# Optimization experiments

Measured on AMD Instinct MI355X. Metric: run time of the kernel, lower is better.

The kernel has to match this reference:

```python
"""Hybrid bidirectional encoder trunk (DEPTH layers) applied to two request groups with shared weights.

Per layer:
  h = RMSNorm(x)
  one combined input projection h @ w_in -> [NA q,k,v | retention q,k,v,g | branch gate logits A,R]
  branch A: 2-D neighbourhood attention on the 64-wide token grid (8x16 clamped window, learned 2-D relative bias)
  branch R: bidirectional multi-scale retention (chunkwise recurrent, one scan per direction, per-head GroupNorm, swish gate)
  each branch projected to D_MODEL, merged by per-channel sigmoid gates from h, then one output projection; residual add
  h = RMSNorm(x); gated MLP with centred depthwise conv (width 3) between up-projection and activation; residual add
Final RMSNorm.

Inputs : x_prompt (BATCH, SEQ, D_MODEL), x_sample (DEC_BATCH, DEC_SEQ, D_MODEL), weights stacked over DEPTH.
Outputs: (y_prompt (BATCH, SEQ, D_MODEL), y_sample (DEC_BATCH, DEC_SEQ, D_MODEL)).
"""
import jax, jax.numpy as jnp
from jax import lax
import numpy as np

D_MODEL = 1024
BATCH = 16
SEQ = 4096
DEPTH = 4
DEC_BATCH = 1
DEC_SEQ = 16384

GRID_W = 64
NA_HEADS = 8
NA_HEAD_DIM = 64
NA_WIDTH = NA_HEADS * NA_HEAD_DIM
NA_WH = 8
NA_WW = 16
RET_HEADS = 4
RET_QK_DIM = 128
RET_V_DIM = 256
RET_QK_WIDTH = RET_HEADS * RET_QK_DIM
RET_V_WIDTH = RET_HEADS * RET_V_DIM
RET_CHUNK = 128
ROPE_BASE = 10000.0
D_FF = 2816
CONV_WIDTH = 3
EPS = 1e-6
SPLIT_SIZES = (NA_WIDTH, NA_WIDTH, NA_WIDTH,
               RET_QK_WIDTH, RET_QK_WIDTH, RET_V_WIDTH, RET_V_WIDTH,
               D_MODEL, D_MODEL)
D_IN = sum(SPLIT_SIZES)


def rms_norm(x, g):
    xf = x.astype(jnp.float32)
    y = xf * lax.rsqrt(jnp.mean(xf * xf, axis=-1, keepdims=True) + EPS)
    return (y * g.astype(jnp.float32)).astype(x.dtype)


def rope_tables(seq_len):
    inv_freq = ROPE_BASE ** (-jnp.arange(0, RET_QK_DIM, 2, dtype=jnp.float32) / RET_QK_DIM)
    ang = jnp.arange(seq_len, dtype=jnp.float32)[:, None] * inv_freq[None, :]
    return jnp.cos(ang)[:, None, :], jnp.sin(ang)[:, None, :]


def apply_rope(x, cos, sin):
    x1, x2 = jnp.split(x, 2, axis=-1)
    return jnp.concatenate([x1 * cos - x2 * sin, x1 * sin + x2 * cos], axis=-1)


def neighborhood_attention(q, k, v, rel_bias):
    """q,k,v: (B, S, H, dh); rel_bias: (H, 2*NA_WH-1, 2*NA_WW-1). Returns (B, S, H*dh)."""
    B, S, H, dh = q.shape
    rows = S // GRID_W
    wh = min(NA_WH, rows)
    scale = dh ** -0.5
    q = q.reshape(B, rows, GRID_W, H, dh)
    k = k.reshape(B, rows, GRID_W, H, dh)
    v = v.reshape(B, rows, GRID_W, H, dh)
    col = np.arange(GRID_W)
    col_start = np.clip(col - NA_WW // 2, 0, GRID_W - NA_WW)
    col_idx = col_start[:, None] + np.arange(NA_WW)[None, :]
    col_bias_idx = (col_idx - col[:, None]) + (NA_WW - 1)

    def one_row(r):
        rs = jnp.clip(r - wh // 2, 0, rows - wh)
        q_r = lax.dynamic_index_in_dim(q, r, axis=1, keepdims=False)
        k_band = lax.dynamic_slice_in_dim(k, rs, wh, axis=1)
        v_band = lax.dynamic_slice_in_dim(v, rs, wh, axis=1)
        k_win = k_band[:, :, col_idx]
        v_win = v_band[:, :, col_idx]
        s = jnp.einsum('bqhd,bwqchd->bhqwc', q_r, k_win).astype(jnp.float32) * scale
        row_bias_idx = (rs + jnp.arange(wh) - r) + (NA_WH - 1)
        bias = rel_bias[:, row_bias_idx[:, None, None], col_bias_idx[None, :, :]]
        s = s + jnp.transpose(bias, (0, 2, 1, 3)).astype(jnp.float32)[None]
        p = jax.nn.softmax(s.reshape(B, H, GRID_W, wh * NA_WW), axis=-1)
        p = p.reshape(B, H, GRID_W, wh, NA_WW).astype(v.dtype)
        return jnp.einsum('bhqwc,bwqchd->bqhd', p, v_win)

    out = lax.map(one_row, jnp.arange(rows))
    return jnp.transpose(out, (1, 0, 2, 3, 4)).reshape(B, S, H * dh)


def retention_scan(q, k, v, log_gamma, inclusive):
    """Chunkwise recurrent retention, one direction.
    q,k: (B,H,S,dk), v: (B,H,S,dv) float32; log_gamma: (H,). Returns (B,H,S,dv)."""
    B, H, S, dk = q.shape
    dv = v.shape[-1]
    C = RET_CHUNK
    N = S // C
    qc = jnp.transpose(q.reshape(B, H, N, C, dk), (2, 0, 1, 3, 4))
    kc = jnp.transpose(k.reshape(B, H, N, C, dk), (2, 0, 1, 3, 4))
    vc = jnp.transpose(v.reshape(B, H, N, C, dv), (2, 0, 1, 3, 4))
    idx = jnp.arange(C, dtype=jnp.float32)
    diff = idx[:, None] - idx[None, :]
    mask = diff >= 0 if inclusive else diff > 0
    lg = log_gamma[:, None, None]
    d_intra = jnp.where(mask[None], jnp.exp(jnp.maximum(diff, 0.0)[None] * lg), 0.0)
    q_decay = jnp.exp((idx + 1.0)[None, :] * log_gamma[:, None])[None, :, :, None]
    k_decay = jnp.exp((C - 1.0 - idx)[None, :] * log_gamma[:, None])[None, :, :, None]
    chunk_decay = jnp.exp(C * log_gamma)[None, :, None, None]

    def step(state, inp):
        q_i, k_i, v_i = inp
        intra = jnp.einsum('bhid,bhjd->bhij', q_i, k_i) * d_intra[None]
        o = jnp.einsum('bhij,bhjv->bhiv', intra, v_i) + \
            jnp.einsum('bhid,bhdv->bhiv', q_i * q_decay, state)
        state = state * chunk_decay + jnp.einsum('bhjd,bhjv->bhdv', k_i * k_decay, v_i)
        return state, o

    state0 = jnp.zeros((B, H, dk, dv), jnp.float32)
    _, o = lax.scan(step, state0, (qc, kc, vc))
    return jnp.transpose(o, (1, 2, 0, 3, 4)).reshape(B, H, S, dv)


def bidirectional_retention(q, k, v, lg_fwd, lg_bwd):
    """q,k: (B,S,H,dk), v: (B,S,H,dv) float32 -> (B,H,S,dv).
    Decay matrix: gamma_f^(n-m) for m<=n, gamma_b^(m-n) for m>n."""
    q = jnp.transpose(q, (0, 2, 1, 3))
    k = jnp.transpose(k, (0, 2, 1, 3))
    v = jnp.transpose(v, (0, 2, 1, 3))
    fwd = retention_scan(q, k, v, lg_fwd, True)
    bwd = retention_scan(q[:, :, ::-1], k[:, :, ::-1], v[:, :, ::-1], lg_bwd, False)[:, :, ::-1]
    return fwd + bwd


def head_group_norm(o, g):
    mu = jnp.mean(o, axis=-1, keepdims=True)
    var = jnp.mean(jnp.square(o - mu), axis=-1, keepdims=True)
    y = (o - mu) * lax.rsqrt(var + EPS)
    B, H, S, dv = o.shape
    y = jnp.transpose(y, (0, 2, 1, 3)).reshape(B, S, H * dv)
    return y * g.astype(jnp.float32)


def centred_depthwise_conv(u, w):
    up = jnp.pad(u, ((0, 0), (1, 1), (0, 0)))
    return up[:, :-2] * w[0] + up[:, 1:-1] * w[1] + up[:, 2:] * w[2]


def trunk(x, norm_mix_g, w_in, na_rel_bias, ret_decay_fwd, ret_decay_bwd, ret_norm_g,
          w_branch_attn, w_branch_ret, w_out, norm_ffn_g, w_up, ffn_conv_w, w_down, norm_final_g):
    B, S, _ = x.shape
    cos, sin = rope_tables(S)
    split_at = np.cumsum(SPLIT_SIZES)[:-1].tolist()
    for l in range(DEPTH):
        h = rms_norm(x, norm_mix_g[l])
        proj = h @ w_in[l]
        na_q, na_k, na_v, r_q, r_k, r_v, r_g, gate_a, gate_r = jnp.split(proj, split_at, axis=-1)
        a = neighborhood_attention(na_q.reshape(B, S, NA_HEADS, NA_HEAD_DIM),
                                   na_k.reshape(B, S, NA_HEADS, NA_HEAD_DIM),
                                   na_v.reshape(B, S, NA_HEADS, NA_HEAD_DIM),
                                   na_rel_bias[l])
        rq = apply_rope(r_q.astype(jnp.float32).reshape(B, S, RET_HEADS, RET_QK_DIM), cos, sin)
        rk = apply_rope(r_k.astype(jnp.float32).reshape(B, S, RET_HEADS, RET_QK_DIM), cos, sin) * (RET_QK_DIM ** -0.5)
        rv = r_v.astype(jnp.float32).reshape(B, S, RET_HEADS, RET_V_DIM)
        ro = bidirectional_retention(rq, rk, rv,
                                     jax.nn.log_sigmoid(ret_decay_fwd[l].astype(jnp.float32)),
                                     jax.nn.log_sigmoid(ret_decay_bwd[l].astype(jnp.float32)))
        ro = (jax.nn.silu(r_g.astype(jnp.float32)) * head_group_norm(ro, ret_norm_g[l])).astype(x.dtype)
        y_a = a @ w_branch_attn[l]
        y_r = ro @ w_branch_ret[l]
        mixed = jax.nn.sigmoid(gate_a) * y_a + jax.nn.sigmoid(gate_r) * y_r
        x = x + mixed @ w_out[l]
        h = rms_norm(x, norm_ffn_g[l])
        u = centred_depthwise_conv(h @ w_up[l], ffn_conv_w[l])
        gate, val = jnp.split(u, 2, axis=-1)
        x = x + (jax.nn.gelu(gate) * val) @ w_down[l]
    return rms_norm(x, norm_final_g)


def setup_inputs(seed: int = 0) -> dict:
    key = jax.random.key(seed)
    ks = jax.random.split(key, 16)
    f32 = jnp.float32

    def nrm(k, shape, scale):
        return jax.random.normal(k, shape, f32) * scale

    base_decay = jnp.log(2.0 ** (5.0 + jnp.arange(RET_HEADS, dtype=f32)) - 1.0)
    return {
        "x_prompt": nrm(ks[0], (BATCH, SEQ, D_MODEL), 1.0),
        "x_sample": nrm(ks[1], (DEC_BATCH, DEC_SEQ, D_MODEL), 1.0),
        "norm_mix_g": 1.0 + nrm(ks[2], (DEPTH, D_MODEL), 0.02),
        "w_in": nrm(ks[3], (DEPTH, D_MODEL, D_IN), D_MODEL ** -0.5),
        "na_rel_bias": nrm(ks[4], (DEPTH, NA_HEADS, 2 * NA_WH - 1, 2 * NA_WW - 1), 0.1),
        "ret_decay_fwd": base_decay[None, :] + nrm(ks[5], (DEPTH, RET_HEADS), 0.1),
        "ret_decay_bwd": base_decay[None, :] + nrm(ks[6], (DEPTH, RET_HEADS), 0.1),
        "ret_norm_g": 1.0 + nrm(ks[7], (DEPTH, RET_V_WIDTH), 0.02),
        "w_branch_attn": nrm(ks[8], (DEPTH, NA_WIDTH, D_MODEL), NA_WIDTH ** -0.5),
        "w_branch_ret": nrm(ks[9], (DEPTH, RET_V_WIDTH, D_MODEL), RET_V_WIDTH ** -0.5),
        "w_out": nrm(ks[10], (DEPTH, D_MODEL, D_MODEL), D_MODEL ** -0.5),
        "norm_ffn_g": 1.0 + nrm(ks[11], (DEPTH, D_MODEL), 0.02),
        "w_up": nrm(ks[12], (DEPTH, D_MODEL, 2 * D_FF), D_MODEL ** -0.5),
        "ffn_conv_w": nrm(ks[13], (DEPTH, CONV_WIDTH, 2 * D_FF), CONV_WIDTH ** -0.5),
        "w_down": nrm(ks[14], (DEPTH, D_FF, D_MODEL), D_FF ** -0.5),
        "norm_final_g": 1.0 + nrm(ks[15], (D_MODEL,), 0.02),
    }


def reference(x_prompt, x_sample, norm_mix_g, w_in, na_rel_bias, ret_decay_fwd, ret_decay_bwd,
              ret_norm_g, w_branch_attn, w_branch_ret, w_out, norm_ffn_g, w_up, ffn_conv_w,
              w_down, norm_final_g):
    y_prompt = trunk(x_prompt, norm_mix_g, w_in, na_rel_bias, ret_decay_fwd, ret_decay_bwd, ret_norm_g,
                     w_branch_attn, w_branch_ret, w_out, norm_ffn_g, w_up, ffn_conv_w, w_down, norm_final_g)
    y_sample = trunk(x_sample, norm_mix_g, w_in, na_rel_bias, ret_decay_fwd, ret_decay_bwd, ret_norm_g,
                     w_branch_attn, w_branch_ret, w_out, norm_ffn_g, w_up, ffn_conv_w, w_down, norm_final_g)
    return (y_prompt, y_sample)
```

## Files before the change

kernel.hip:

```cpp
#include <hip/hip_runtime.h>
#include <hip/hip_cooperative_groups.h>
#include <cstdio>
namespace cg = cooperative_groups;

#define LAS __attribute__((address_space(3)))
typedef unsigned short bf16_t;
typedef short bf16x8 __attribute__((ext_vector_type(8)));
typedef short bf16x4 __attribute__((ext_vector_type(4)));
typedef float f32x4 __attribute__((ext_vector_type(4)));
typedef float f32x16 __attribute__((ext_vector_type(16)));
typedef unsigned u32x4 __attribute__((ext_vector_type(4)));
typedef unsigned u32x2 __attribute__((ext_vector_type(2)));

constexpr int D = 1024, MG = 16384, NPROJ = 5120, NPT = 2048, DFF = 2816, DFF2 = 5632, DEPTH = 4, NGROUPS = 5, DIN = 6656;
constexpr float EPS = 1e-6f;
constexpr int NTHREADS = 512;
constexpr int LDS_BYTES = 131072 + 1024;

constexpr size_t WS_CTL = 0;
constexpr size_t WS_LG2 = 32768;
constexpr size_t WS_ROWSS1 = 262144;
constexpr size_t WS_ROWSS2 = WS_ROWSS1 + (size_t)MG * 16 * 4;
constexpr size_t WS_COSN = WS_ROWSS2 + (size_t)MG * 16 * 4;
constexpr size_t TAB_BYTES = (size_t)16384 * 64 * 4;
constexpr size_t WS_SINN = WS_COSN + TAB_BYTES;
constexpr size_t WS_COST = WS_SINN + TAB_BYTES;
constexpr size_t WS_SINT = WS_COST + TAB_BYTES;
constexpr size_t WS_W = WS_SINT + TAB_BYTES;
constexpr size_t W_IN_OFF = 0;
constexpr size_t W_A_OFF = W_IN_OFF + (size_t)7168 * 1024 * 2;
constexpr size_t W_R_OFF = W_A_OFF + (size_t)1024 * 512 * 2;
constexpr size_t W_O_OFF = W_R_OFF + (size_t)1024 * 1024 * 2;
constexpr size_t W_UP_OFF = W_O_OFF + (size_t)1024 * 1024 * 2;
constexpr size_t W_D_OFF = W_UP_OFF + (size_t)5632 * 1024 * 2;
constexpr size_t W_LAYER = W_D_OFF + (size_t)1024 * 2816 * 2;
constexpr size_t WS_XB = WS_W + W_LAYER * DEPTH;
constexpr size_t WS_PROJ = WS_XB + (size_t)MG * D * 2;
constexpr size_t WS_PROJT = WS_PROJ + (size_t)MG * NPROJ * 2;
constexpr size_t WS_A = WS_PROJT + (size_t)NPT * MG * 2;
constexpr size_t WS_RO = WS_A + (size_t)MG * 512 * 2;
constexpr size_t WS_TMP = WS_RO + (size_t)MG * D * 2;
constexpr size_t WS_MIXED = WS_TMP + (size_t)MG * D * 2;
constexpr size_t WS_STLOC = WS_MIXED + (size_t)MG * D * 2;
constexpr size_t WS_ST = WS_STLOC + (size_t)128 * 4 * 2 * 32768 * 4;
constexpr size_t WS_END = WS_ST + (size_t)128 * 4 * 2 * 32768 * 2;
static_assert((size_t)MG * DFF2 * 2 <= (size_t)MG * NPROJ * 2 + (size_t)NPT * MG * 2, "u must fit over proj+projT");
static_assert((size_t)MG * DFF * 2 <= (size_t)128 * 4 * 2 * 32768 * 4, "act must fit over STloc");
static_assert(WS_END <= ((size_t)1 << 30), "workspace over 1 GiB");

struct Params {
    const float* x_prompt; const float* x_sample; const float* norm_mix_g; const float* w_in; const float* na_rel_bias;
    const float* dec_f; const float* dec_b; const float* ret_norm_g; const float* w_ba; const float* w_br; const float* w_out;
    const float* norm_ffn_g; const float* w_up; const float* conv_w; const float* w_down; const float* norm_final_g;
    float* out; unsigned char* ws;
};

typedef __bf16 bf16v2_t __attribute__((ext_vector_type(2)));
typedef float f32v2_t __attribute__((ext_vector_type(2)));
__device__ __forceinline__ unsigned cvt_pk_bf16(float lo, float hi) { const f32v2_t v = {lo, hi}; const bf16v2_t r = __builtin_convertvector(v, bf16v2_t); return __builtin_bit_cast(unsigned, r); }
__device__ __forceinline__ float bf_lo(unsigned w) { return __uint_as_float(w << 16); }
__device__ __forceinline__ float bf_hi(unsigned w) { return __uint_as_float(w & 0xffff0000u); }
__device__ __forceinline__ float bf2f(bf16_t b) { return __uint_as_float(((unsigned)b) << 16); }
__device__ __forceinline__ float sigmoidf_(float x) { return 1.0f / (1.0f + __expf(-x)); }
__device__ __forceinline__ void unpack8(const u32x4 w, float* f) { f[0] = bf_lo(w.x); f[1] = bf_hi(w.x); f[2] = bf_lo(w.y); f[3] = bf_hi(w.y); f[4] = bf_lo(w.z); f[5] = bf_hi(w.z); f[6] = bf_lo(w.w); f[7] = bf_hi(w.w); }
__device__ __forceinline__ u32x4 pack8(const float* f) { u32x4 w; w.x = cvt_pk_bf16(f[0], f[1]); w.y = cvt_pk_bf16(f[2], f[3]); w.z = cvt_pk_bf16(f[4], f[5]); w.w = cvt_pk_bf16(f[6], f[7]); return w; }
__device__ __forceinline__ f32x16 mfma32(bf16x8 a, bf16x8 b, f32x16 c) { return __builtin_amdgcn_mfma_f32_32x32x16_bf16(a, b, c, 0, 0, 0); }
__device__ __forceinline__ int otid() { int t = threadIdx.x; asm volatile("" : "+v"(t)); return t; }
__device__ __forceinline__ int ogrid() { int g = gridDim.x; asm volatile("" : "+s"(g)); return g; }
__device__ __forceinline__ f32x16 zero16() { return (f32x16){0.f, 0.f, 0.f, 0.f, 0.f, 0.f, 0.f, 0.f, 0.f, 0.f, 0.f, 0.f, 0.f, 0.f, 0.f, 0.f}; }
__device__ __forceinline__ float sum16(const float* p) { const f32x4 a = *(const f32x4*)p, b = *(const f32x4*)(p + 4), c = *(const f32x4*)(p + 8), d = *(const f32x4*)(p + 12); const f32x4 t = (a + b) + (c + d); return (t[0] + t[1]) + (t[2] + t[3]); }
__device__ __forceinline__ float shx(float v, int m, int lane) { return __int_as_float(__builtin_amdgcn_ds_bpermute((lane ^ m) << 2, __float_as_int(v))); }
__device__ __forceinline__ float wave_sum(float v, int lane) { v += shx(v, 32, lane); v += shx(v, 16, lane); v += shx(v, 8, lane); v += shx(v, 4, lane); v += shx(v, 2, lane); v += shx(v, 1, lane); return v; }

namespace pg8 {
constexpr int BM = 256, BK = 64, HALF = 128, HTB = HALF * BK * 2, STAGE_BYTES = 8 * HTB, NXCD = 8, WGM = 8;
__host__ __device__ __forceinline__ int lds_byte(int r, int c) { const int st = (r >> 4) * 2 + (c >> 5), rr = r & 15, cc = c & 31, ob = rr * 64 + cc * 2; return st * 1024 + (ob ^ (((ob >> 9) & 1) << 5)); }
__host__ __device__ __forceinline__ void stage_rc(int b, int& R, int& C) { const int st = b / 1024, sb = b % 1024, swz = sb ^ (((sb >> 9) & 1) << 5); R = (st >> 1) * 16 + swz / 64; C = (st & 1) * 32 + (swz % 64) / 2; }
__host__ __device__ __forceinline__ int perm32(int rho) { const int n = rho >> 4, i = rho & 15; return 8 * (i >> 2) + 4 * n + (i & 3); }
struct Unit { int pm, pn; };
struct Gemm { const bf16_t* A; const bf16_t* Bt; int M, N, K; };
struct StaticOrder {
    int nM, nN, nwg, G, c;
    __host__ __device__ void init(int M, int N, int G_, int c_) { nM = M / BM; nN = N / BM; nwg = nM * nN; G = G_; c = c_; }
    __host__ __device__ bool next(int i, Unit& u) const {
        const long L = (long)i * G + c; if (L >= nwg) return false;
        int wgid = (int)L; { const int q = nwg / NXCD, r = nwg % NXCD, xcd = wgid % NXCD, off = wgid / NXCD; wgid = (xcd < r ? xcd * (q + 1) : r * (q + 1) + (xcd - r) * q) + off; }
        const int nig = WGM * nN, gid = wgid / nig, fm = gid * WGM, gsz = (nM - fm) < WGM ? (nM - fm) : WGM;
        u.pm = fm + ((wgid % nig) % gsz); u.pn = (wgid % nig) / gsz; return true;
    }
    __device__ __forceinline__ void a_ready(const Unit&) const {}
    __device__ __forceinline__ void done(const Unit&) const {}
};

template <class Epi, class Sched>
__device__ __forceinline__ void gemm_phase(LAS unsigned char* lds, const Gemm g, const Sched& S, const Epi& E) {
    const int tid = otid(), wid = __builtin_amdgcn_readfirstlane(tid >> 6), lane = tid & 63, wr = wid >> 2, wc = wid & 3, fr = lane & 15, fq = lane >> 4;
    const int K = g.K, nt = K / BK;
    unsigned voffA[2], voffB[2];
#pragma unroll
    for (int i = 0; i < 2; ++i) { int R, C; stage_rc(tid * 16 + i * 8192, R, C); const int Rb = Epi::PERM ? ((R & ~31) + perm32(R & 31)) : R;
        voffA[i] = (unsigned)(R * K + C) * 2u; voffB[i] = (unsigned)(Rb * K + C) * 2u; }
    const size_t kstep = (size_t)(BK * 2);
    const size_t hstep = (size_t)HALF * K * 2;
    const size_t tstep = 2 * hstep;
    const unsigned ldsw = (unsigned)wid * 1024u;
    const int aoff = lds_byte(wr * 64 + fr, fq * 8), boff = lds_byte(wc * 32 + fr, fq * 8);
#define PG8_SA(b, h) (((b) * 2 + (h)) * HTB)
#define PG8_SB(b, h) ((4 + (b) * 2 + (h)) * HTB)
#define PG8_STAGE(bufoff, gbase, voff) do { _Pragma("unroll") for (int _i = 0; _i < 2; ++_i) \
        __builtin_amdgcn_global_load_lds((const unsigned*)((const char*)(gbase) + (voff)[_i]), (LAS unsigned*)(lds + (bufoff) + ldsw + _i * 8192), 16, 0, 0); } while (0)
#define PG8_LDA(dst, b, h) do { _Pragma("unroll") for (int m = 0; m < 4; ++m) _Pragma("unroll") for (int k = 0; k < 2; ++k) dst[m][k] = *(const LAS bf16x8*)(lds + PG8_SA(b, h) + aoff + m * 2048 + k * 1024); } while (0)
#define PG8_LDB(dst, b, h) do { _Pragma("unroll") for (int n = 0; n < 2; ++n) _Pragma("unroll") for (int k = 0; k < 2; ++k) dst[n][k] = *(const LAS bf16x8*)(lds + PG8_SB(b, h) + boff + n * 2048 + k * 1024); } while (0)
#define PG8_MMA(ai, bj, At, Bt) do { __builtin_amdgcn_s_setprio(1); _Pragma("unroll") for (int m = 0; m < 4; ++m) _Pragma("unroll") for (int n = 0; n < 2; ++n) _Pragma("unroll") for (int k = 0; k < 2; ++k) \
        acc[ai][bj][m][n] = __builtin_amdgcn_mfma_f32_16x16x32_bf16(Bt[n][k], At[m][k], acc[ai][bj][m][n], 0, 0, 0); __builtin_amdgcn_s_setprio(0); } while (0)
#define PG8_WAIT_V(n) asm volatile("s_waitcnt vmcnt(" #n ")" ::: "memory")
#define PG8_WAIT_L(n) asm volatile("s_waitcnt lgkmcnt(" #n ")" ::: "memory")
#define PG8_BAR __builtin_amdgcn_s_barrier()
#define PG8_SCHED __builtin_amdgcn_sched_barrier(0)
    Unit cur, nxt; int ui = 0;
    if (!S.next(0, cur)) return;
    f32x4 acc[2][2][4][2];
#pragma unroll
    for (int a = 0; a < 2; ++a)
#pragma unroll
        for (int b = 0; b < 2; ++b)
#pragma unroll
            for (int m = 0; m < 4; ++m)
#pragma unroll
                for (int n = 0; n < 2; ++n) acc[a][b][m][n] = (f32x4){0.f, 0.f, 0.f, 0.f};
    bf16x8 At[4][2], B0[2][2], B1[2][2];
    const char* cA = (const char*)g.A + (size_t)cur.pm * tstep; const char* cB = (const char*)g.Bt + (size_t)cur.pn * tstep;
    S.a_ready(cur);
    PG8_STAGE(PG8_SB(0, 0), cB, voffB); PG8_STAGE(PG8_SA(0, 0), cA, voffA); PG8_STAGE(PG8_SB(0, 1), cB + hstep, voffB); PG8_STAGE(PG8_SA(0, 1), cA + hstep, voffA);
    if (wr == 1) PG8_BAR;
    PG8_WAIT_V(4); PG8_BAR;
    PG8_STAGE(PG8_SB(1, 0), cB + kstep, voffB); PG8_STAGE(PG8_SA(1, 0), cA + kstep, voffA); PG8_STAGE(PG8_SB(1, 1), cB + hstep + kstep, voffB);
    PG8_WAIT_V(6); PG8_BAR;
    for (;;) {
        const bool has_next = S.next(ui + 1, nxt);
        const char* nA = has_next ? (const char*)g.A + (size_t)nxt.pm * tstep : cA; const char* nB = has_next ? (const char*)g.Bt + (size_t)nxt.pn * tstep : cB;
        for (int t = 0; t < nt; t += 2) {
            const bool last = (t == nt - 2);
            const char* a1 = cA + (size_t)(t + 1) * kstep;
            const char* a2 = last ? nA : cA + (size_t)(t + 2) * kstep; const char* b2 = last ? nB : cB + (size_t)(t + 2) * kstep;
            const char* a3 = a2 + kstep; const char* b3 = b2 + kstep;
            if (last && has_next) S.a_ready(nxt);
            PG8_LDB(B0, 0, 0); PG8_SCHED; PG8_LDA(At, 0, 0); PG8_STAGE(PG8_SA(1, 1), a1 + hstep, voffA);
            PG8_WAIT_L(8); PG8_BAR; PG8_WAIT_L(0); PG8_MMA(0, 0, At, B0); PG8_BAR; PG8_SCHED;
            PG8_LDB(B1, 0, 1); PG8_STAGE(PG8_SB(0, 0), b2, voffB);
            PG8_BAR; PG8_WAIT_L(0); PG8_MMA(0, 1, At, B1); PG8_BAR;
            PG8_LDA(At, 0, 1); PG8_STAGE(PG8_SA(0, 0), a2, voffA);
            PG8_BAR; PG8_WAIT_L(0); PG8_MMA(1, 0, At, B0); PG8_BAR; PG8_SCHED;
            PG8_STAGE(PG8_SB(0, 1), b2 + hstep, voffB);
            PG8_WAIT_V(6); PG8_BAR; PG8_MMA(1, 1, At, B1); PG8_BAR;
            PG8_LDB(B0, 1, 0); PG8_SCHED; PG8_LDA(At, 1, 0); PG8_STAGE(PG8_SA(0, 1), a2 + hstep, voffA);
            PG8_WAIT_L(8); PG8_BAR; PG8_WAIT_L(0); PG8_MMA(0, 0, At, B0); PG8_BAR; PG8_SCHED;
            PG8_LDB(B1, 1, 1); PG8_STAGE(PG8_SB(1, 0), b3, voffB);
            PG8_BAR; PG8_WAIT_L(0); PG8_MMA(0, 1, At, B1); PG8_BAR;
            PG8_LDA(At, 1, 1); PG8_STAGE(PG8_SA(1, 0), a3, voffA);
            PG8_BAR; PG8_WAIT_L(0); PG8_MMA(1, 0, At, B0); PG8_BAR; PG8_SCHED;
            PG8_STAGE(PG8_SB(1, 1), b3 + hstep, voffB);
            PG8_WAIT_V(6); PG8_BAR; PG8_MMA(1, 1, At, B1); PG8_BAR;
        }
        E(acc, cur, wr, wc, fr, fq); S.done(cur);
        if (!has_next) break;
#pragma unroll
        for (int a = 0; a < 2; ++a)
#pragma unroll
            for (int b = 0; b < 2; ++b)
#pragma unroll
                for (int m = 0; m < 4; ++m)
#pragma unroll
                    for (int n = 0; n < 2; ++n) acc[a][b][m][n] = (f32x4){0.f, 0.f, 0.f, 0.f};
        cur = nxt; cA = nA; cB = nB; ++ui;
    }
    PG8_WAIT_V(0);
    if (wr == 0) PG8_BAR;
    PG8_BAR;
#undef PG8_SA
#undef PG8_SB
#undef PG8_STAGE
#undef PG8_LDA
#undef PG8_LDB
#undef PG8_MMA
#undef PG8_WAIT_V
#undef PG8_WAIT_L
#undef PG8_BAR
#undef PG8_SCHED
}

struct EpiRowScale {
    static constexpr bool PERM = true;
    bf16_t* O; int ldc; const float* rowss;
    __device__ __forceinline__ void operator()(const f32x4 (&acc)[2][2][4][2], const Unit& u, int wr, int wc, int fr, int fq) const {
        const int row0 = u.pm * BM + wr * 64 + fr, col0 = u.pn * BM + wc * 32 + 8 * fq;
#pragma unroll
        for (int ai = 0; ai < 2; ++ai)
#pragma unroll
            for (int m = 0; m < 4; ++m) { const int row = row0 + ai * HALF + m * 16; const float rs = rsqrtf(sum16(rowss + (size_t)row * 16) * (1.0f / 1024.0f) + EPS);
                bf16_t* rowp = O + (size_t)row * ldc + col0;
#pragma unroll
                for (int bj = 0; bj < 2; ++bj) { const f32x4 v0 = acc[ai][bj][m][0] * rs, v1 = acc[ai][bj][m][1] * rs;
                    u32x4 w; w.x = cvt_pk_bf16(v0[0], v0[1]); w.y = cvt_pk_bf16(v0[2], v0[3]); w.z = cvt_pk_bf16(v1[0], v1[1]); w.w = cvt_pk_bf16(v1[2], v1[3]);
                    *(u32x4*)(rowp + bj * HALF) = w; } }
    }
};
struct EpiColScale {
    static constexpr bool PERM = true;
    bf16_t* O; int ldc; const float* colss;
    __device__ __forceinline__ void operator()(const f32x4 (&acc)[2][2][4][2], const Unit& u, int wr, int wc, int fr, int fq) const {
        const int row0 = u.pm * BM + wr * 64 + fr, col0 = u.pn * BM + wc * 32 + 8 * fq;
        f32x4 sc[2][2];
#pragma unroll
        for (int bj = 0; bj < 2; ++bj)
#pragma unroll
            for (int n = 0; n < 2; ++n) { f32x4 s;
#pragma unroll
                for (int j = 0; j < 4; ++j) s[j] = sum16(colss + (size_t)(col0 + bj * HALF + 4 * n + j) * 16);
                sc[bj][n] = (f32x4){rsqrtf(s[0] * (1.0f / 1024.0f) + EPS), rsqrtf(s[1] * (1.0f / 1024.0f) + EPS), rsqrtf(s[2] * (1.0f / 1024.0f) + EPS), rsqrtf(s[3] * (1.0f / 1024.0f) + EPS)}; }
#pragma unroll
        for (int ai = 0; ai < 2; ++ai)
#pragma unroll
            for (int m = 0; m < 4; ++m) { const int row = row0 + ai * HALF + m * 16; bf16_t* rowp = O + (size_t)row * ldc + col0;
#pragma unroll
                for (int bj = 0; bj < 2; ++bj) { const f32x4 v0 = acc[ai][bj][m][0] * sc[bj][0], v1 = acc[ai][bj][m][1] * sc[bj][1];
                    u32x4 w; w.x = cvt_pk_bf16(v0[0], v0[1]); w.y = cvt_pk_bf16(v0[2], v0[3]); w.z = cvt_pk_bf16(v1[0], v1[1]); w.w = cvt_pk_bf16(v1[2], v1[3]);
                    *(u32x4*)(rowp + bj * HALF) = w; } }
    }
};
struct EpiGate {
    static constexpr bool PERM = true;
    const bf16_t* gate; const bf16_t* addsrc; bf16_t* O;
    __device__ __forceinline__ void operator()(const f32x4 (&acc)[2][2][4][2], const Unit& u, int wr, int wc, int fr, int fq) const {
        const int row0 = u.pm * BM + wr * 64 + fr, col0 = u.pn * BM + wc * 32 + 8 * fq;
#pragma unroll
        for (int ai = 0; ai < 2; ++ai)
#pragma unroll
            for (int m = 0; m < 4; ++m) { const int row = row0 + ai * HALF + m * 16;
#pragma unroll
                for (int bj = 0; bj < 2; ++bj) { const int col = col0 + bj * HALF;
                    float gf[8], r[8]; unpack8(*(const u32x4*)(gate + (size_t)row * NPROJ + col), gf);
                    const f32x4 v0 = acc[ai][bj][m][0], v1 = acc[ai][bj][m][1];
#pragma unroll
                    for (int j = 0; j < 4; ++j) { r[j] = v0[j] * sigmoidf_(gf[j]); r[4 + j] = v1[j] * sigmoidf_(gf[4 + j]); }
                    if (addsrc) { float af[8]; unpack8(*(const u32x4*)(addsrc + (size_t)row * D + col), af);
#pragma unroll
                        for (int j = 0; j < 8; ++j) r[j] += af[j]; }
                    *(u32x4*)(O + (size_t)row * D + col) = pack8(r); } }
    }
};
struct EpiResid {
    static constexpr bool PERM = true;
    const float* base; float* out; bf16_t* xb; float* rowss;
    __device__ __forceinline__ void operator()(const f32x4 (&acc)[2][2][4][2], const Unit& u, int wr, int wc, int fr, int fq) const {
        const int row0 = u.pm * BM + wr * 64 + fr, col0 = u.pn * BM + wc * 32 + 8 * fq;
#pragma unroll
        for (int ai = 0; ai < 2; ++ai)
#pragma unroll
            for (int m = 0; m < 4; ++m) { const int row = row0 + ai * HALF + m * 16; float ss = 0.f;
#pragma unroll
                for (int bj = 0; bj < 2; ++bj) { const size_t off = (size_t)row * D + col0 + bj * HALF;
                    const f32x4 b0 = *(const f32x4*)(base + off), b1 = *(const f32x4*)(base + off + 4);
                    const f32x4 v0 = acc[ai][bj][m][0] + b0, v1 = acc[ai][bj][m][1] + b1;
                    *(f32x4*)(out + off) = v0; *(f32x4*)(out + off + 4) = v1;
                    u32x4 w; w.x = cvt_pk_bf16(v0[0], v0[1]); w.y = cvt_pk_bf16(v0[2], v0[3]); w.z = cvt_pk_bf16(v1[0], v1[1]); w.w = cvt_pk_bf16(v1[2], v1[3]);
                    *(u32x4*)(xb + off) = w;
                    ss += v0[0] * v0[0] + v0[1] * v0[1] + v0[2] * v0[2] + v0[3] * v0[3] + v1[0] * v1[0] + v1[1] * v1[1] + v1[2] * v1[2] + v1[3] * v1[3]; }
                { const int ln = fr + 16 * fq; ss += shx(ss, 16, ln); ss += shx(ss, 32, ln); }
                if (fq == 0) rowss[(size_t)row * 16 + u.pn * 4 + wc] = ss; }
    }
};
}

__device__ __forceinline__ int win_srccol(int nd) {
    if (nd < 1024) return nd;
    if (nd < 1536) return 1536 + (nd - 1024);
    if (nd < 2048) return 2048 + (nd - 1536);
    if (nd < 3072) return 3584 + (nd - 2048);
    if (nd < 4096) return 4608 + (nd - 3072);
    if (nd < 5120) return 5632 + (nd - 4096);
    nd -= 5120;
    if (nd < 512) return 1024 + nd;
    if (nd < 1024) return 2048 + (nd - 512);
    return 2560 + (nd - 1024);
}
__device__ __forceinline__ void conv_tile(const float* __restrict__ src, int ld_src, int k0, int nsrc0, bf16_t* dst, int ldd, int ndst0, const float* gsc, LAS float* tile) {
    const int t = otid();
#pragma unroll
    for (int i = 0; i < 2; ++i) { const int r = (t >> 4) + 32 * i, c = (t & 15) * 4;
        const float4 v = *(const float4*)(src + (size_t)(k0 + r) * ld_src + nsrc0 + c);
        const float s = gsc ? gsc[k0 + r] : 1.0f;
        tile[r * 65 + c] = v.x * s; tile[r * 65 + c + 1] = v.y * s; tile[r * 65 + c + 2] = v.z * s; tile[r * 65 + c + 3] = v.w * s; }
    __syncthreads();
    { const int n = t >> 3, k8 = (t & 7) * 8; float f[8];
#pragma unroll
      for (int j = 0; j < 8; ++j) f[j] = tile[(k8 + j) * 65 + n];
      *(u32x4*)(dst + (size_t)(ndst0 + n) * ldd + k0 + k8) = pack8(f); }
    __syncthreads();
}
__device__ __forceinline__ void phase_prologue(const Params& P, LAS unsigned char* lds) {
    LAS float* tile = (LAS float*)lds;
    constexpr int T_IN = 16 * 112, T_A = 8 * 16, T_R = 16 * 16, T_O = 16 * 16, T_UP = 16 * 88, T_D = 44 * 16, T_L = T_IN + T_A + T_R + T_O + T_UP + T_D;
    for (int job = blockIdx.x; job < T_L * DEPTH; job += ogrid()) {
        const int l = job / T_L; int r = job % T_L;
        unsigned char* wl = P.ws + WS_W + (size_t)l * W_LAYER;
        if (r < T_IN) { const int kt = r / 112, ntile = r % 112; conv_tile(P.w_in + (size_t)l * D * DIN, DIN, kt * 64, win_srccol(ntile * 64), (bf16_t*)(wl + W_IN_OFF), 1024, ntile * 64, P.norm_mix_g + l * D, tile); continue; }
        r -= T_IN;
        if (r < T_A) { const int kt = r / 16, ntile = r % 16; conv_tile(P.w_ba + (size_t)l * 512 * D, D, kt * 64, ntile * 64, (bf16_t*)(wl + W_A_OFF), 512, ntile * 64, nullptr, tile); continue; }
        r -= T_A;
        if (r < T_R) { const int kt = r / 16, ntile = r % 16; conv_tile(P.w_br + (size_t)l * D * D, D, kt * 64, ntile * 64, (bf16_t*)(wl + W_R_OFF), 1024, ntile * 64, nullptr, tile); continue; }
        r -= T_R;
        if (r < T_O) { const int kt = r / 16, ntile = r % 16; conv_tile(P.w_out + (size_t)l * D * D, D, kt * 64, ntile * 64, (bf16_t*)(wl + W_O_OFF), 1024, ntile * 64, nullptr, tile); continue; }
        r -= T_O;
        if (r < T_UP) { const int kt = r / 88, ntile = r % 88; conv_tile(P.w_up + (size_t)l * D * DFF2, DFF2, kt * 64, ntile * 64, (bf16_t*)(wl + W_UP_OFF), 1024, ntile * 64, P.norm_ffn_g + l * D, tile); continue; }
        r -= T_UP;
        { const int kt = r / 16, ntile = r % 16; conv_tile(P.w_down + (size_t)l * DFF * D, D, kt * 64, ntile * 64, (bf16_t*)(wl + W_D_OFF), DFF, ntile * 64, nullptr, tile); }
    }
    if (blockIdx.x == 0 && otid() < DEPTH * 4) { const int i = otid(); float* tab = (float*)(P.ws + WS_LG2);
        tab[2 * i] = -log1pf(expf(-P.dec_f[i])) * 1.4426950408889634f; tab[2 * i + 1] = -log1pf(expf(-P.dec_b[i])) * 1.4426950408889634f; }
    float* cosN = (float*)(P.ws + WS_COSN); float* sinN = (float*)(P.ws + WS_SINN); float* cosT = (float*)(P.ws + WS_COST); float* sinT = (float*)(P.ws + WS_SINT);
    for (int idx = blockIdx.x * NTHREADS + otid(); idx < 16384 * 64; idx += ogrid() * NTHREADS) {
        const int pos = idx >> 6, i = idx & 63;
        const float invf = powf(10000.0f, -(float)i / 64.0f);
        const float ang = (float)pos * invf;
        const float c = cosf(ang), s = sinf(ang);
        cosN[idx] = c; sinN[idx] = s; cosT[(size_t)i * 16384 + pos] = c; sinT[(size_t)i * 16384 + pos] = s;
    }
}

__device__ __forceinline__ void phase_init(const float* __restrict__ xin, bf16_t* xb, float* rowss1, float* rowss2) {
    const int tid = otid(), lane = tid & 63, nw = ogrid() * 8;
    for (int row = blockIdx.x * 8 + (tid >> 6); row < MG; row += nw) {
        const float4* p = (const float4*)(xin + (size_t)row * D); float ss = 0.f;
#pragma unroll
        for (int i = 0; i < 4; ++i) { const float4 v = p[lane + 64 * i]; ss += v.x * v.x + v.y * v.y + v.z * v.z + v.w * v.w;
            u32x2 w; w.x = cvt_pk_bf16(v.x, v.y); w.y = cvt_pk_bf16(v.z, v.w); *(u32x2*)(xb + (size_t)row * D + (lane + 64 * i) * 4) = w; }
        ss = wave_sum(ss, lane);
        if (lane < 16) rowss1[(size_t)row * 16 + lane] = lane == 0 ? ss : 0.f;
    }
}
__device__ __forceinline__ void phase_final(float* xo, const float* rowss1, const float* __restrict__ gfin) {
    const int tid = otid(), lane = tid & 63, nw = ogrid() * 8;
    for (int row = blockIdx.x * 8 + (tid >> 6); row < MG; row += nw) {
        float4* p = (float4*)(xo + (size_t)row * D); const float rs = rsqrtf(sum16(rowss1 + (size_t)row * 16) * (1.0f / 1024.0f) + EPS);
#pragma unroll
        for (int i = 0; i < 4; ++i) { float4 v = p[lane + 64 * i]; const float4 g = ((const float4*)gfin)[lane + 64 * i];
            v.x *= rs * g.x; v.y *= rs * g.y; v.z *= rs * g.z; v.w *= rs * g.w; p[lane + 64 * i] = v; }
    }
}
__device__ __forceinline__ float gelu_tanh(float x) { const float y = 1.5957691216057308f * (x + 0.044715f * x * x * x); return x / (1.0f + __expf(-y)); }
__device__ __forceinline__ void phase_convact(const bf16_t* __restrict__ u, bf16_t* act, const float* __restrict__ cw  , int seqlen, float* rowss2) {
    const int gt = blockIdx.x * NTHREADS + otid(), nth = ogrid() * NTHREADS;
    for (int id = gt; id < 2048 * 352; id += nth) {
        const int tb = id / 352, c = (id % 352) * 8, t0 = tb * 8;
        const u32x4 z = (u32x4){0u, 0u, 0u, 0u};
        u32x4 g[10], v[10];
        const bool has_prev = (t0 % seqlen) != 0, has_next = ((t0 + 8) % seqlen) != 0;
#pragma unroll
        for (int r = 0; r < 10; ++r) { const bool ok = (r == 0) ? has_prev : ((r == 9) ? has_next : true);
            g[r] = z; v[r] = z;
            if (ok) { g[r] = *(const u32x4*)(u + (size_t)(t0 - 1 + r) * DFF2 + c); v[r] = *(const u32x4*)(u + (size_t)(t0 - 1 + r) * DFF2 + DFF + c); } }
        float wg[3][8], wv[3][8];
#pragma unroll
        for (int k = 0; k < 3; ++k) {
            const f32x4 a0 = *(const f32x4*)(cw + k * DFF2 + c), a1 = *(const f32x4*)(cw + k * DFF2 + c + 4);
            const f32x4 b0 = *(const f32x4*)(cw + k * DFF2 + DFF + c), b1 = *(const f32x4*)(cw + k * DFF2 + DFF + c + 4);
#pragma unroll
            for (int j = 0; j < 4; ++j) { wg[k][j] = a0[j]; wg[k][4 + j] = a1[j]; wv[k][j] = b0[j]; wv[k][4 + j] = b1[j]; } }
#pragma unroll
        for (int i = 0; i < 8; ++i) {
            float a[8], b[8], cc[8], r[8], gg[8], vv[8];
            unpack8(g[i], a); unpack8(g[i + 1], b); unpack8(g[i + 2], cc);
#pragma unroll
            for (int j = 0; j < 8; ++j) gg[j] = a[j] * wg[0][j] + b[j] * wg[1][j] + cc[j] * wg[2][j];
            unpack8(v[i], a); unpack8(v[i + 1], b); unpack8(v[i + 2], cc);
#pragma unroll
            for (int j = 0; j < 8; ++j) vv[j] = a[j] * wv[0][j] + b[j] * wv[1][j] + cc[j] * wv[2][j];
#pragma unroll
            for (int j = 0; j < 8; ++j) r[j] = gelu_tanh(gg[j]) * vv[j];
            *(u32x4*)(act + (size_t)(t0 + i) * DFF + c) = pack8(r);
        }
    }
}

constexpr int NA_LDS_WAVE = 12288;
struct NaFrags { bf16x8 k[4]; u32x2 v[2][2][2]; };
__device__ __forceinline__ void na_load(NaFrags& f, const bf16_t* __restrict__ proj, const bf16_t* __restrict__ projT, int ktok, int h, int c, int hh) {
    const bf16_t* kp = proj + (size_t)(ktok + c) * NPROJ + 512 + h * 64 + 8 * hh;
#pragma unroll
    for (int s = 0; s < 4; ++s) f.k[s] = *(const bf16x8*)(kp + 16 * s);
#pragma unroll
    for (int dt = 0; dt < 2; ++dt)
#pragma unroll
        for (int s2 = 0; s2 < 2; ++s2) { const bf16_t* vp = projT + (size_t)(h * 64 + dt * 32 + c) * MG + (ktok + 16 * s2 + 4 * hh);
            f.v[dt][s2][0] = *(const u32x2*)vp; f.v[dt][s2][1] = *(const u32x2*)(vp + 8); }
}
__device__ __forceinline__ void na_item(const bf16_t* __restrict__ proj, const bf16_t* __restrict__ projT, bf16_t* aout, const float* __restrict__ relb  , int item, int seqlen, LAS unsigned char* lds, int w, int lane) {
    const int c = lane & 31, hh = lane >> 5;
    const int R = item >> 3, h = item & 7;
    const int rps = seqlen >> 6, seq = R / rps, r = R % rps;
    int rs = r - 4; rs = rs < 0 ? 0 : rs; rs = rs > rps - 8 ? rps - 8 : rs;
    const int qtok0 = seq * seqlen + r * 64, ktok0 = seq * seqlen + rs * 64;
    LAS float* bias = (LAS float*)(lds + w * NA_LDS_WAVE);
    LAS bf16_t* Otile = (LAS bf16_t*)(lds + w * NA_LDS_WAVE + 2048);
    for (int i = lane; i < 465; i += 64) bias[i] = relb[h * 465 + i];
    bf16x8 qf[2][4];
#pragma unroll
    for (int qh = 0; qh < 2; ++qh) { const bf16_t* qp = proj + (size_t)(qtok0 + 32 * qh + c) * NPROJ + h * 64 + 8 * hh;
#pragma unroll
        for (int s = 0; s < 4; ++s) qf[qh][s] = *(const bf16x8*)(qp + 16 * s); }
    f32x16 O[2][2];
    float mrun[2], lrun[2]; int cs[2];
#pragma unroll
    for (int qh = 0; qh < 2; ++qh) { O[qh][0] = zero16(); O[qh][1] = zero16(); mrun[qh] = -1e30f; lrun[qh] = 0.f;
        int x = 32 * qh + c - 8; x = x < 0 ? 0 : x; x = x > 48 ? 48 : x; cs[qh] = x; }
    NaFrags cur, nxt;
    na_load(cur, proj, projT, ktok0, h, c, hh);
#pragma unroll 1
    for (int t = 0; t < 16; ++t) {
        if (t + 1 < 16) na_load(nxt, proj, projT, ktok0 + 32 * (t + 1), h, c, hh);
        const int kr = rs + (t >> 1), chalf = t & 1, brow = (kr - r + 7) * 31;
#pragma unroll
        for (int qh = 0; qh < 2; ++qh) {
            f32x16 x = zero16();
#pragma unroll
            for (int s = 0; s < 4; ++s) x = mfma32(cur.k[s], qf[qh][s], x);
            const int qc = 32 * qh + c; float mt = -1e30f;
#pragma unroll
            for (int rg = 0; rg < 16; ++rg) { const int kc = 32 * chalf + (rg & 3) + 8 * (rg >> 2) + 4 * hh;
                const bool valid = (kc >= cs[qh]) && (kc < cs[qh] + 16);
                float sv = -1e30f;
                if (valid) sv = x[rg] * 0.125f + bias[brow + kc - qc + 15];
                x[rg] = sv; mt = fmaxf(mt, sv); }
            mt = fmaxf(mt, shx(mt, 32, lane));
            const float mnew = fmaxf(mrun[qh], mt), alpha = __expf(mrun[qh] - mnew);
            mrun[qh] = mnew;
            float ps = 0.f;
#pragma unroll
            for (int rg = 0; rg < 16; ++rg) { const float p = (x[rg] > -1e29f) ? __expf(x[rg] - mnew) : 0.f; x[rg] = p; ps += p; }
            lrun[qh] = lrun[qh] * alpha + ps;
            O[qh][0] *= alpha; O[qh][1] *= alpha;
#pragma unroll
            for (int s2 = 0; s2 < 2; ++s2) {
                u32x4 pw; pw.x = cvt_pk_bf16(x[8 * s2 + 0], x[8 * s2 + 1]); pw.y = cvt_pk_bf16(x[8 * s2 + 2], x[8 * s2 + 3]); pw.z = cvt_pk_bf16(x[8 * s2 + 4], x[8 * s2 + 5]); pw.w = cvt_pk_bf16(x[8 * s2 + 6], x[8 * s2 + 7]);
                const bf16x8 pb = __builtin_bit_cast(bf16x8, pw);
#pragma unroll
                for (int dt = 0; dt < 2; ++dt) { u32x4 aw; aw.x = cur.v[dt][s2][0].x; aw.y = cur.v[dt][s2][0].y; aw.z = cur.v[dt][s2][1].x; aw.w = cur.v[dt][s2][1].y;
                    O[qh][dt] = mfma32(__builtin_bit_cast(bf16x8, aw), pb, O[qh][dt]); } }
        }
        cur = nxt;
    }
#pragma unroll
    for (int qh = 0; qh < 2; ++qh) { const float inv = 1.0f / (lrun[qh] + shx(lrun[qh], 32, lane));
#pragma unroll
        for (int dt = 0; dt < 2; ++dt)
#pragma unroll
            for (int g4 = 0; g4 < 4; ++g4) { u32x2 pw; pw.x = cvt_pk_bf16(O[qh][dt][4 * g4] * inv, O[qh][dt][4 * g4 + 1] * inv); pw.y = cvt_pk_bf16(O[qh][dt][4 * g4 + 2] * inv, O[qh][dt][4 * g4 + 3] * inv);
                *(LAS u32x2*)(Otile + (32 * qh + c) * 72 + dt * 32 + 8 * g4 + 4 * hh) = pw; } }
#pragma unroll
    for (int i = 0; i < 8; ++i) { const int id = lane + 64 * i, q = id >> 3, d8 = (id & 7) * 8;
        *(u32x4*)(aout + (size_t)(qtok0 + q) * 512 + h * 64 + d8) = *(const LAS u32x4*)(Otile + q * 72 + d8); }
}

constexpr int KT_STRIDE = 136;
__device__ __forceinline__ void r1_item(const bf16_t* __restrict__ projT, float* stloc, const float* __restrict__ cosT, const float* __restrict__ sinT, float lgf2, float lgb2, int item, int seqlen, LAS unsigned char* lds) {
    const int tid = otid(), w = __builtin_amdgcn_readfirstlane(tid >> 6), lane = tid & 63, c = lane & 31, hh = lane >> 5;
    const int ch = item >> 2, h = item & 3, tok0 = ch * 128, pos0 = tok0 % seqlen;
    LAS bf16_t* KTf = (LAS bf16_t*)lds; LAS bf16_t* KTb = (LAS bf16_t*)(lds + 128 * KT_STRIDE * 2);
    const float scale = 0.08838834764831845f;
#pragma unroll
    for (int it = 0; it < 2; ++it) {
        const int id = tid + NTHREADS * it, d = id >> 4, t8 = id & 15;
        float k1[8], k2[8];
        unpack8(*(const u32x4*)(projT + (size_t)(512 + h * 128 + d) * MG + tok0 + 8 * t8), k1);
        unpack8(*(const u32x4*)(projT + (size_t)(512 + h * 128 + d + 64) * MG + tok0 + 8 * t8), k2);
        const f32x4 c0 = *(const f32x4*)(cosT + (size_t)d * 16384 + pos0 + 8 * t8), c1 = *(const f32x4*)(cosT + (size_t)d * 16384 + pos0 + 8 * t8 + 4);
        const f32x4 s0 = *(const f32x4*)(sinT + (size_t)d * 16384 + pos0 + 8 * t8), s1 = *(const f32x4*)(sinT + (size_t)d * 16384 + pos0 + 8 * t8 + 4);
        float f1[8], f2[8], b1[8], b2[8];
#pragma unroll
        for (int j = 0; j < 8; ++j) { const float cv = j < 4 ? c0[j & 3] : c1[j & 3], sv = j < 4 ? s0[j & 3] : s1[j & 3];
            const float r1 = (k1[j] * cv - k2[j] * sv) * scale, r2 = (k1[j] * sv + k2[j] * cv) * scale;
            const int tl = 8 * t8 + j; const float df = exp2f((float)(127 - tl) * lgf2), db = exp2f((float)tl * lgb2);
            f1[j] = r1 * df; f2[j] = r2 * df; b1[j] = r1 * db; b2[j] = r2 * db; }
        *(LAS u32x4*)(KTf + d * KT_STRIDE + 8 * t8) = pack8(f1); *(LAS u32x4*)(KTf + (d + 64) * KT_STRIDE + 8 * t8) = pack8(f2);
        *(LAS u32x4*)(KTb + d * KT_STRIDE + 8 * t8) = pack8(b1); *(LAS u32x4*)(KTb + (d + 64) * KT_STRIDE + 8 * t8) = pack8(b2);
    }
    __syncthreads();
    bf16x8 af[8];
    { const bf16_t* vp = projT + (size_t)(1024 + h * 256 + 32 * w + c) * MG + tok0 + 8 * hh;
#pragma unroll
      for (int s = 0; s < 8; ++s) af[s] = *(const bf16x8*)(vp + 16 * s); }
#pragma unroll
    for (int dir = 0; dir < 2; ++dir) {
        LAS bf16_t* KT = dir ? KTb : KTf;
        float* dst = stloc + ((size_t)(ch * 4 + h) * 2 + dir) * 32768;
#pragma unroll
        for (int ct = 0; ct < 4; ++ct) {
            f32x16 acc = zero16();
#pragma unroll
            for (int s = 0; s < 8; ++s) { const bf16x8 bfr = *(const LAS bf16x8*)(KT + (32 * ct + c) * KT_STRIDE + 16 * s + 8 * hh); acc = mfma32(af[s], bfr, acc); }
#pragma unroll
            for (int rg = 0; rg < 16; ++rg) { const int dv = 32 * w + (rg & 3) + 8 * (rg >> 2) + 4 * hh; dst[dv * 128 + 32 * ct + c] = acc[rg]; }
        }
    }
    __syncthreads();
}

__device__ __forceinline__ void phase_scan(const float* __restrict__ stloc, bf16_t* st, const float* __restrict__ decf, const float* __restrict__ decb, int seqlen) {
    const int gt = blockIdx.x * NTHREADS + otid(), nth = ogrid() * NTHREADS;
    if (seqlen == 4096) {
        constexpr int NCH = 32, NTASK = 4 * 4 * 2 * 8192;
        for (int id0 = gt; id0 < NTASK; id0 += 2 * nth) {
            size_t base[2]; int dirs[2]; float cd[2]; bool ok[2];
#pragma unroll
            for (int k = 0; k < 2; ++k) { const int id = id0 + k * nth; ok[k] = id < NTASK; const int idc = ok[k] ? id : id0;
                const int e4 = idc & 8191, dir = (idc >> 13) & 1, h = (idc >> 14) & 3, seq = idc >> 16;
                const float x = dir ? decb[h] : decf[h]; cd[k] = exp2f(-128.0f * log1pf(expf(-x)) * 1.4426950408889634f);
                dirs[k] = dir; base[k] = ((size_t)(seq * NCH * 4 + h) * 2 + dir) * 32768 + (size_t)e4 * 4; }
            float zz = 0.f; asm volatile("" : "+v"(zz));
            f32x4 S[2] = {(f32x4){zz, zz, zz, zz}, (f32x4){zz, zz, zz, zz}};
            for (int i0 = 0; i0 < NCH; i0 += 4) {
                f32x4 loc[2][4];
#pragma unroll
                for (int k = 0; k < 2; ++k)
#pragma unroll
                    for (int j = 0; j < 4; ++j) { const int ci = dirs[k] ? (NCH - 1 - (i0 + j)) : (i0 + j); loc[k][j] = *(const f32x4*)(stloc + base[k] + (size_t)ci * (4 * 2 * 32768)); }
#pragma unroll
                for (int j = 0; j < 4; ++j)
#pragma unroll
                    for (int k = 0; k < 2; ++k) { const int ci = dirs[k] ? (NCH - 1 - (i0 + j)) : (i0 + j);
                        u32x2 wv; wv.x = cvt_pk_bf16(S[k][0], S[k][1]); wv.y = cvt_pk_bf16(S[k][2], S[k][3]);
                        if (ok[k]) *(u32x2*)(st + base[k] + (size_t)ci * (4 * 2 * 32768)) = wv;
                        S[k] = S[k] * cd[k] + loc[k][j]; }
            }
        }
    } else {
        constexpr int NCH = 128, NTASK = 4 * 2 * 16384;
        typedef float f32x2 __attribute__((ext_vector_type(2)));
        for (int id = gt; id < NTASK; id += nth) {
            const int e2 = id & 16383, dir = (id >> 14) & 1, h = (id >> 15) & 3;
            const float x = dir ? decb[h] : decf[h]; const float cd = exp2f(-128.0f * log1pf(expf(-x)) * 1.4426950408889634f);
            const size_t base = ((size_t)h * 2 + dir) * 32768 + (size_t)e2 * 2;
            float zz = 0.f; asm volatile("" : "+v"(zz));
            f32x2 S = (f32x2){zz, zz};
            for (int i0 = 0; i0 < NCH; i0 += 8) {
                f32x2 loc[8];
#pragma unroll
                for (int j = 0; j < 8; ++j) { const int ci = dir ? (NCH - 1 - (i0 + j)) : (i0 + j); loc[j] = *(const f32x2*)(stloc + base + (size_t)ci * (4 * 2 * 32768)); }
#pragma unroll
                for (int j = 0; j < 8; ++j) { const int ci = dir ? (NCH - 1 - (i0 + j)) : (i0 + j);
                    *(unsigned*)(st + base + (size_t)ci * (4 * 2 * 32768)) = cvt_pk_bf16(S[0], S[1]);
                    S = S * cd + loc[j]; }
            }
        }
    }
}

constexpr int OL_STRIDE = 264;
__device__ __forceinline__ void r3_item(const bf16_t* __restrict__ proj, const bf16_t* __restrict__ projT, const bf16_t* __restrict__ st, bf16_t* ro,
                        const float* __restrict__ cosN, const float* __restrict__ sinN, const float* __restrict__ gn  , float lgf2, float lgb2,
                        int item, int seqlen, LAS unsigned char* lds) {
    const int tid = otid(), w = __builtin_amdgcn_readfirstlane(tid >> 6), lane = tid & 63, c = lane & 31, hh = lane >> 5;
    const int ch = item >> 2, h = item & 3, tok0 = ch * 128, pos0 = tok0 % seqlen;
    LAS bf16_t* Ql = (LAS bf16_t*)lds; LAS bf16_t* Kl = (LAS bf16_t*)(lds + 34816); LAS bf16_t* Pl = (LAS bf16_t*)(lds + 69632);
    LAS float* stat = (LAS float*)(lds + 104448);
    LAS bf16_t* Ol = (LAS bf16_t*)lds;
    const float scale = 0.08838834764831845f;
#pragma unroll
    for (int it = 0; it < 2; ++it) {
        const int id = tid + NTHREADS * it, t = id >> 3, d8 = (id & 7) * 8;
        const f32x4 c0 = *(const f32x4*)(cosN + (size_t)(pos0 + t) * 64 + d8), c1 = *(const f32x4*)(cosN + (size_t)(pos0 + t) * 64 + d8 + 4);
        const f32x4 s0 = *(const f32x4*)(sinN + (size_t)(pos0 + t) * 64 + d8), s1 = *(const f32x4*)(sinN + (size_t)(pos0 + t) * 64 + d8 + 4);
        float a[8], b[8], o1[8], o2[8];
        const bf16_t* qp = proj + (size_t)(tok0 + t) * NPROJ + 1024 + h * 128 + d8;
        unpack8(*(const u32x4*)qp, a); unpack8(*(const u32x4*)(qp + 64), b);
#pragma unroll
        for (int j = 0; j < 8; ++j) { const float cv = j < 4 ? c0[j & 3] : c1[j & 3], sv = j < 4 ? s0[j & 3] : s1[j & 3]; o1[j] = a[j] * cv - b[j] * sv; o2[j] = a[j] * sv + b[j] * cv; }
        *(LAS u32x4*)(Ql + t * KT_STRIDE + d8) = pack8(o1); *(LAS u32x4*)(Ql + t * KT_STRIDE + 64 + d8) = pack8(o2);
        const bf16_t* kp = proj + (size_t)(tok0 + t) * NPROJ + 1536 + h * 128 + d8;
        unpack8(*(const u32x4*)kp, a); unpack8(*(const u32x4*)(kp + 64), b);
#pragma unroll
        for (int j = 0; j < 8; ++j) { const float cv = j < 4 ? c0[j & 3] : c1[j & 3], sv = j < 4 ? s0[j & 3] : s1[j & 3]; o1[j] = (a[j] * cv - b[j] * sv) * scale; o2[j] = (a[j] * sv + b[j] * cv) * scale; }
        *(LAS u32x4*)(Kl + t * KT_STRIDE + d8) = pack8(o1); *(LAS u32x4*)(Kl + t * KT_STRIDE + 64 + d8) = pack8(o2);
    }
    __syncthreads();
    { const int kt = w >> 1;
      bf16x8 kf[8];
#pragma unroll
      for (int s = 0; s < 8; ++s) kf[s] = *(const LAS bf16x8*)(Kl + (32 * kt + c) * KT_STRIDE + 16 * s + 8 * hh);
#pragma unroll
      for (int q2 = 0; q2 < 2; ++q2) { const int tqt = 2 * (w & 1) + q2;
          f32x16 x = zero16();
#pragma unroll
          for (int s = 0; s < 8; ++s) { const bf16x8 qf = *(const LAS bf16x8*)(Ql + (32 * tqt + c) * KT_STRIDE + 16 * s + 8 * hh); x = mfma32(kf[s], qf, x); }
          const int n = 32 * tqt + c;
#pragma unroll
          for (int g4 = 0; g4 < 4; ++g4) { float pv[4];
#pragma unroll
              for (int j = 0; j < 4; ++j) { const int mk = 32 * kt + 8 * g4 + 4 * hh + j; const int diff = n - mk;
                  const float dec = diff >= 0 ? exp2f((float)diff * lgf2) : exp2f((float)(-diff) * lgb2); pv[j] = x[4 * g4 + j] * dec; }
              u32x2 pw; pw.x = cvt_pk_bf16(pv[0], pv[1]); pw.y = cvt_pk_bf16(pv[2], pv[3]);
              *(LAS u32x2*)(Pl + n * KT_STRIDE + 32 * kt + 8 * g4 + 4 * hh) = pw; } } }
    __syncthreads();
    f32x16 acc[4];
#pragma unroll
    for (int q = 0; q < 4; ++q) acc[q] = zero16();
    const size_t stb = ((size_t)(ch * 4 + h) * 2) * 32768 + (size_t)(32 * w + c) * 128 + 8 * hh;
#pragma unroll
    for (int s = 0; s < 8; ++s) { const bf16x8 a = *(const bf16x8*)(st + stb + 32768 + 16 * s);
#pragma unroll
        for (int q = 0; q < 4; ++q) { const bf16x8 b = *(const LAS bf16x8*)(Ql + (32 * q + c) * KT_STRIDE + 16 * s + 8 * hh); acc[q] = mfma32(a, b, acc[q]); } }
#pragma unroll
    for (int q = 0; q < 4; ++q) { const int n = 32 * q + c; const float f = exp2f((float)(128 - n) * lgb2 - (float)(n + 1) * lgf2); acc[q] *= f; }
#pragma unroll
    for (int s = 0; s < 8; ++s) { const bf16x8 a = *(const bf16x8*)(st + stb + 16 * s);
#pragma unroll
        for (int q = 0; q < 4; ++q) { const bf16x8 b = *(const LAS bf16x8*)(Ql + (32 * q + c) * KT_STRIDE + 16 * s + 8 * hh); acc[q] = mfma32(a, b, acc[q]); } }
#pragma unroll
    for (int q = 0; q < 4; ++q) { const int n = 32 * q + c; const float f = exp2f((float)(n + 1) * lgf2); acc[q] *= f; }
    { const bf16_t* vp = projT + (size_t)(1024 + h * 256 + 32 * w + c) * MG + tok0 + 8 * hh;
#pragma unroll
      for (int s = 0; s < 8; ++s) { const bf16x8 a = *(const bf16x8*)(vp + 16 * s);
#pragma unroll
          for (int q = 0; q < 4; ++q) { const bf16x8 b = *(const LAS bf16x8*)(Pl + (32 * q + c) * KT_STRIDE + 16 * s + 8 * hh); acc[q] = mfma32(a, b, acc[q]); } } }
#pragma unroll
    for (int q = 0; q < 4; ++q) { float s1 = 0.f, s2 = 0.f;
#pragma unroll
        for (int i = 0; i < 16; ++i) { s1 += acc[q][i]; s2 += acc[q][i] * acc[q][i]; }
        s1 += shx(s1, 32, lane); s2 += shx(s2, 32, lane);
        if (hh == 0) { stat[(w * 128 + 32 * q + c) * 2] = s1; stat[(w * 128 + 32 * q + c) * 2 + 1] = s2; } }
    __syncthreads();
#pragma unroll
    for (int q = 0; q < 4; ++q) { float s1 = 0.f, s2 = 0.f; const int n = 32 * q + c;
#pragma unroll
        for (int k = 0; k < 8; ++k) { s1 += stat[(k * 128 + n) * 2]; s2 += stat[(k * 128 + n) * 2 + 1]; }
        const float mu = s1 * (1.0f / 256.0f); float var = s2 * (1.0f / 256.0f) - mu * mu; var = var < 0.f ? 0.f : var; const float rs = rsqrtf(var + EPS);
#pragma unroll
        for (int g4 = 0; g4 < 4; ++g4) { u32x2 pw; pw.x = cvt_pk_bf16((acc[q][4 * g4] - mu) * rs, (acc[q][4 * g4 + 1] - mu) * rs); pw.y = cvt_pk_bf16((acc[q][4 * g4 + 2] - mu) * rs, (acc[q][4 * g4 + 3] - mu) * rs);
            *(LAS u32x2*)(Ol + n * OL_STRIDE + 32 * w + 8 * g4 + 4 * hh) = pw; } }
    __syncthreads();
#pragma unroll
    for (int it = 0; it < 8; ++it) { const int id = tid + NTHREADS * it, tq = id >> 5, d8 = (id & 31) * 8;
        float y[8], rg[8], o[8]; unpack8(*(const LAS u32x4*)(Ol + tq * OL_STRIDE + d8), y);
        unpack8(*(const u32x4*)(proj + (size_t)(tok0 + tq) * NPROJ + 2048 + h * 256 + d8), rg);
        const f32x4 g0 = *(const f32x4*)(gn + h * 256 + d8), g1 = *(const f32x4*)(gn + h * 256 + d8 + 4);
#pragma unroll
        for (int j = 0; j < 8; ++j) { const float gv = j < 4 ? g0[j & 3] : g1[j & 3]; o[j] = rg[j] * sigmoidf_(rg[j]) * y[j] * gv; }
        *(u32x4*)(ro + (size_t)(tok0 + tq) * D + h * 256 + d8) = pack8(o); }
    __syncthreads();
}


#define XB_TMO      128
#define XB_XCNT(j)  (256  + 64 * (j))
#define XB_XSUB(j)  (1280 + 64 * (j))
#define XB_XGEN(j)  (2304 + 64 * (j))
#define XB_TOP      3328
#define XB_TOPGEN   3392
#define XCD_BAR_WORDS 3456
#define XB_SPIN_CAP (1u << 22)
__device__ __forceinline__ unsigned xb_ld(unsigned* p)              { return __hip_atomic_load(p, __ATOMIC_RELAXED, __HIP_MEMORY_SCOPE_AGENT); }
__device__ __forceinline__ unsigned xb_add(unsigned* p, unsigned v) { return __hip_atomic_fetch_add(p, v, __ATOMIC_RELAXED, __HIP_MEMORY_SCOPE_AGENT); }
__device__ __forceinline__ unsigned xb_xcc_id() { return (unsigned)__builtin_amdgcn_s_getreg((3 << 11) | 20) & 0xFu; }
#define XB_SPIN(cond, bar) do { unsigned _sp = 0; while (cond) { __builtin_amdgcn_s_sleep(1); \
    if ((++_sp & 255u) == 0u) { if (xb_ld(&(bar)[XB_TMO])) break; if (_sp > XB_SPIN_CAP) { atomicAdd(&(bar)[XB_TMO], 1u); break; } } } } while (0)
struct XcdBarrier { unsigned* bar; unsigned x; volatile LAS unsigned* st; };
__device__ __forceinline__ XcdBarrier xcd_barrier_post(unsigned* bar, volatile LAS unsigned* st) {
    XcdBarrier b; b.bar = bar; b.x = xb_xcc_id(); b.st = st;
    if (threadIdx.x == 0) (void)xb_add(&bar[XB_XCNT(b.x)], 1u);
    return b;
}
__device__ __forceinline__ void xcd_barrier_complete(unsigned* bar, unsigned x, unsigned& nloc, unsigned& nx) {
    const unsigned G = gridDim.x * gridDim.y * gridDim.z;
    unsigned sum, cnt, mine, sp = 0u;
    for (;;) {
        sum = 0u; cnt = 0u; mine = 0u;
#pragma unroll
        for (unsigned j = 0; j < 16; ++j) { const unsigned c = xb_ld(&bar[XB_XCNT(j)]); sum += c; cnt += (c > 0u) ? 1u : 0u; mine = (j == x) ? c : mine; }
        if (sum == G) break;
        __builtin_amdgcn_s_sleep(1);
        if ((++sp & 255u) == 0u) { if (xb_ld(&bar[XB_TMO])) break; if (sp > XB_SPIN_CAP) { atomicAdd(&bar[XB_TMO], 1u); break; } }
    }
    nloc = mine > 0u ? mine : 1u; nx = cnt > 0u ? cnt : 1u;
}
__device__ __forceinline__ void xcd_barrier(const XcdBarrier& b) {
    asm volatile("s_waitcnt vmcnt(0)" ::: "memory");
    __syncthreads();
    if (threadIdx.x == 0) {
        unsigned* bar = b.bar;
        __builtin_amdgcn_s_waitcnt(0);
        unsigned nloc = b.st[0], nx = b.st[1];
        if (nloc == 0u) { xcd_barrier_complete(bar, b.x, nloc, nx); b.st[0] = nloc; b.st[1] = nx; }
        const unsigned old = xb_add(&bar[XB_XSUB(b.x)], 1u);
        const unsigned gen = old / nloc;
        if (old + 1u == (gen + 1u) * nloc) {
            __builtin_amdgcn_fence(__ATOMIC_RELEASE, "agent");
            asm volatile("s_waitcnt vmcnt(0)" ::: "memory");
            const unsigned og = xb_add(&bar[XB_TOP], 1u);
            const unsigned tg = og / nx;
            if (og + 1u == (tg + 1u) * nx) xb_add(&bar[XB_TOPGEN], 1u);
            else XB_SPIN(xb_ld(&bar[XB_TOPGEN]) == tg, bar);
            __builtin_amdgcn_fence(__ATOMIC_ACQUIRE, "agent");
            xb_add(&bar[XB_XGEN(b.x)], 1u);
            asm volatile("s_waitcnt vmcnt(0)" ::: "memory");
        } else {
            XB_SPIN(xb_ld(&bar[XB_XGEN(b.x)]) == gen, bar);
            __builtin_amdgcn_fence(__ATOMIC_ACQUIRE, "agent");
            asm volatile("s_waitcnt vmcnt(0)" ::: "memory");
        }
    }
    __syncthreads();
}

__device__ __forceinline__ unsigned char* opq(unsigned char* p) { asm volatile("" : "+s"(p)); return p; }
#define WSP(T, off) ((T*)(opq(P.ws) + (off)))
#define XBAR() do { XcdBarrier _b; _b.bar = (unsigned*)(opq(P.ws) + WS_CTL); _b.x = (unsigned)__builtin_amdgcn_readfirstlane((int)xb_xcc_id()); _b.st = (volatile LAS unsigned*)(lds + 131072); xcd_barrier(_b); } while (0)
__global__ void __launch_bounds__(NTHREADS, 2) fwd_megakernel(Params P) {
    extern __shared__ __attribute__((aligned(16))) unsigned char lds_raw[];
    LAS unsigned char* lds = (LAS unsigned char*)lds_raw;
    cg::grid_group grid = cg::this_grid();
    const int G = ogrid(), bid = blockIdx.x;
    volatile LAS unsigned* xst = (volatile LAS unsigned*)(lds + 131072);
    if (threadIdx.x < 4) xst[threadIdx.x] = 0u;
    __syncthreads();
    (void)xcd_barrier_post((unsigned*)(P.ws + WS_CTL), xst);

    phase_prologue(P, lds);
    grid.sync();
    XBAR();

    for (int grp = 0; grp < NGROUPS; ++grp) {
        const float* xin = grp < 4 ? P.x_prompt + (size_t)grp * MG * D : P.x_sample;
        float* xo = P.out + (size_t)grp * MG * D;
        const int seqlen = grp < 4 ? 4096 : 16384;
        phase_init(xin, WSP(bf16_t, WS_XB), WSP(float, WS_ROWSS1), WSP(float, WS_ROWSS2));
        XBAR();
        for (int l = 0; l < DEPTH; ++l) {
            const size_t wl = WS_W + (size_t)l * W_LAYER;
            { pg8::Gemm g{WSP(bf16_t, WS_XB), WSP(const bf16_t, wl + W_IN_OFF), MG, NPROJ, D}; pg8::StaticOrder S; S.init(MG, NPROJ, G, bid);
              pg8::EpiRowScale E{WSP(bf16_t, WS_PROJ), NPROJ, WSP(float, WS_ROWSS1)}; pg8::gemm_phase(lds, g, S, E); }
            { pg8::Gemm g{WSP(const bf16_t, wl + W_IN_OFF + (size_t)NPROJ * D * 2), WSP(bf16_t, WS_XB), NPT, MG, D}; pg8::StaticOrder S; S.init(NPT, MG, G, bid);
              pg8::EpiColScale E{WSP(bf16_t, WS_PROJT), MG, WSP(float, WS_ROWSS1)}; pg8::gemm_phase(lds, g, S, E); }
            XBAR();
            { { const int tid = otid(), wv = __builtin_amdgcn_readfirstlane(tid >> 6), ln = tid & 63;
                for (int it = bid * 8 + wv; it < 2048; it += G * 8) na_item(WSP(bf16_t, WS_PROJ), WSP(bf16_t, WS_PROJT), WSP(bf16_t, WS_A), P.na_rel_bias + (size_t)l * 8 * 465, it, seqlen, lds, wv, ln);
                __syncthreads(); }
              for (int it = bid; it < 512; it += G) { const int h = it & 3;
                  const float* tab = WSP(const float, WS_LG2) + (l * 4 + h) * 2; const float lgf2 = tab[0], lgb2 = tab[1];
                  r1_item(WSP(bf16_t, WS_PROJT), WSP(float, WS_STLOC), WSP(float, WS_COST), WSP(float, WS_SINT), lgf2, lgb2, it, seqlen, lds); } }
            XBAR();
            phase_scan(WSP(float, WS_STLOC), WSP(bf16_t, WS_ST), P.dec_f + l * 4, P.dec_b + l * 4, seqlen);
            XBAR();
            for (int it = bid; it < 512; it += G) { const int h = it & 3;
                const float* tab = WSP(const float, WS_LG2) + (l * 4 + h) * 2; const float lgf2 = tab[0], lgb2 = tab[1];
                r3_item(WSP(bf16_t, WS_PROJ), WSP(bf16_t, WS_PROJT), WSP(bf16_t, WS_ST), WSP(bf16_t, WS_RO), WSP(float, WS_COSN), WSP(float, WS_SINN), P.ret_norm_g + (size_t)l * 1024, lgf2, lgb2, it, seqlen, lds); }
            XBAR();
            { pg8::Gemm g{WSP(bf16_t, WS_A), WSP(const bf16_t, wl + W_A_OFF), MG, D, 512}; pg8::StaticOrder S; S.init(MG, D, G, bid);
              pg8::EpiGate E{WSP(bf16_t, WS_PROJ) + 3072, nullptr, WSP(bf16_t, WS_TMP)}; pg8::gemm_phase(lds, g, S, E); }
            { pg8::Gemm g{WSP(bf16_t, WS_RO), WSP(const bf16_t, wl + W_R_OFF), MG, D, D}; pg8::StaticOrder S; S.init(MG, D, G, bid);
              pg8::EpiGate E{WSP(bf16_t, WS_PROJ) + 4096, WSP(bf16_t, WS_TMP), WSP(bf16_t, WS_MIXED)}; pg8::gemm_phase(lds, g, S, E); }
            XBAR();
            { pg8::Gemm g{WSP(bf16_t, WS_MIXED), WSP(const bf16_t, wl + W_O_OFF), MG, D, D}; pg8::StaticOrder S; S.init(MG, D, G, bid);
              pg8::EpiResid E{l == 0 ? xin : xo, xo, WSP(bf16_t, WS_XB), WSP(float, WS_ROWSS2)}; pg8::gemm_phase(lds, g, S, E); }
            XBAR();
            { pg8::Gemm g{WSP(bf16_t, WS_XB), WSP(const bf16_t, wl + W_UP_OFF), MG, DFF2, D}; pg8::StaticOrder S; S.init(MG, DFF2, G, bid);
              pg8::EpiRowScale E{WSP(bf16_t, WS_PROJ), DFF2, WSP(float, WS_ROWSS2)}; pg8::gemm_phase(lds, g, S, E); }
            XBAR();
            phase_convact(WSP(bf16_t, WS_PROJ), WSP(bf16_t, WS_STLOC), P.conv_w + (size_t)l * 3 * DFF2, seqlen, WSP(float, WS_ROWSS2));
            XBAR();
            { pg8::Gemm g{WSP(bf16_t, WS_STLOC), WSP(const bf16_t, wl + W_D_OFF), MG, D, DFF}; pg8::StaticOrder S; S.init(MG, D, G, bid);
              pg8::EpiResid E{xo, xo, WSP(bf16_t, WS_XB), WSP(float, WS_ROWSS1)}; pg8::gemm_phase(lds, g, S, E); }
            XBAR();
        }
        phase_final(xo, WSP(float, WS_ROWSS1), P.norm_final_g);
        XBAR();
    }
}

extern "C" void kernel_launch(void* const* d_in, const int* in_sizes, int n_in, void* d_out, int out_size, void* d_ws, size_t ws_size, hipStream_t stream) {
    static int grid_blocks = 0;
    if (grid_blocks == 0) {
        if (n_in != 16 || ws_size < WS_END) { fprintf(stderr, "kernel_launch: unexpected n_in %d or ws_size %zu (< %zu)\n", n_in, ws_size, (size_t)WS_END); grid_blocks = -1; return; }
        int dev = 0, cus = 0, per_cu = 0;
        hipGetDevice(&dev);
        hipDeviceGetAttribute(&cus, hipDeviceAttributeMultiprocessorCount, dev);
        if (hipFuncSetAttribute((const void*)fwd_megakernel, hipFuncAttributeMaxDynamicSharedMemorySize, LDS_BYTES) != hipSuccess) { fprintf(stderr, "kernel_launch: hipFuncSetAttribute failed\n"); grid_blocks = -1; return; }
        hipOccupancyMaxActiveBlocksPerMultiprocessor(&per_cu, (const void*)fwd_megakernel, NTHREADS, LDS_BYTES);
        if (per_cu < 1) { fprintf(stderr, "kernel_launch: occupancy query says %d blocks per CU\n", per_cu); per_cu = 1; }
        (void)hipGetLastError();
        grid_blocks = cus;
    }
    if (grid_blocks < 0) return;
    if (hipMemsetAsync((char*)d_ws + WS_CTL, 0, 16384, stream) != hipSuccess) { fprintf(stderr, "kernel_launch: memset of barrier words failed\n"); return; }
    Params p{};
    p.x_prompt = (const float*)d_in[0]; p.x_sample = (const float*)d_in[1]; p.norm_mix_g = (const float*)d_in[2]; p.w_in = (const float*)d_in[3]; p.na_rel_bias = (const float*)d_in[4];
    p.dec_f = (const float*)d_in[5]; p.dec_b = (const float*)d_in[6]; p.ret_norm_g = (const float*)d_in[7]; p.w_ba = (const float*)d_in[8]; p.w_br = (const float*)d_in[9]; p.w_out = (const float*)d_in[10];
    p.norm_ffn_g = (const float*)d_in[11]; p.w_up = (const float*)d_in[12]; p.conv_w = (const float*)d_in[13]; p.w_down = (const float*)d_in[14]; p.norm_final_g = (const float*)d_in[15];
    p.out = (float*)d_out; p.ws = (unsigned char*)d_ws;
    void* args[] = {&p};
    hipError_t e = hipLaunchCooperativeKernel((const void*)fwd_megakernel, dim3(grid_blocks), dim3(NTHREADS), args, LDS_BYTES, stream);
    if (e != hipSuccess) fprintf(stderr, "kernel_launch: cooperative launch failed: %s (grid %d)\n", hipGetErrorString(e), grid_blocks);
}
```

Before: 21.10 ms.

## Keep residual in bf16, store retention local states in bf16, precompute rstd in LDS

Several changes at once. The fp32 residual stream is replaced by the bf16 copy, so the residual epilogues no longer read and write fp32 x. Per-chunk retention states are stored as bf16, halving scan traffic. Per-row RMS rsqrt values are precomputed per unit into a new LDS region instead of being summed in every epilogue, and some global loads in r1/r3 are hoisted earlier to overlap latency. The bf16 residual accumulation across layers reduces precision, and the extra LDS use raises the per-block footprint.

Measured after the change: 19.48 ms. 1.08x faster.

```diff
diff --git a/kernel.hip b/kernel.hip
--- a/kernel.hip
+++ b/kernel.hip
@@ -15,7 +15,8 @@
 constexpr int D = 1024, MG = 16384, NPROJ = 5120, NPT = 2048, DFF = 2816, DFF2 = 5632, DEPTH = 4, NGROUPS = 5, DIN = 6656;
 constexpr float EPS = 1e-6f;
 constexpr int NTHREADS = 512;
-constexpr int LDS_BYTES = 131072 + 1024;
+constexpr int LDS_RSTD_OFF = 131072 + 1024;
+constexpr int LDS_BYTES = 131072 + 1024 + 8192;
 
 constexpr size_t WS_CTL = 0;
 constexpr size_t WS_LG2 = 32768;
@@ -77,7 +78,7 @@
 __host__ __device__ __forceinline__ int lds_byte(int r, int c) { const int st = (r >> 4) * 2 + (c >> 5), rr = r & 15, cc = c & 31, ob = rr * 64 + cc * 2; return st * 1024 + (ob ^ (((ob >> 9) & 1) << 5)); }
 __host__ __device__ __forceinline__ void stage_rc(int b, int& R, int& C) { const int st = b / 1024, sb = b % 1024, swz = sb ^ (((sb >> 9) & 1) << 5); R = (st >> 1) * 16 + swz / 64; C = (st & 1) * 32 + (swz % 64) / 2; }
 __host__ __device__ __forceinline__ int perm32(int rho) { const int n = rho >> 4, i = rho & 15; return 8 * (i >> 2) + 4 * n + (i & 3); }
-struct Unit { int pm, pn; };
+struct Unit { int pm, pn, idx; };
 struct Gemm { const bf16_t* A; const bf16_t* Bt; int M, N, K; };
 struct StaticOrder {
     int nM, nN, nwg, G, c;
@@ -119,6 +120,7 @@
 #define PG8_SCHED __builtin_amdgcn_sched_barrier(0)
     Unit cur, nxt; int ui = 0;
     if (!S.next(0, cur)) return;
+    cur.idx = 0;
     f32x4 acc[2][2][4][2];
 #pragma unroll
     for (int a = 0; a < 2; ++a)
@@ -137,7 +139,7 @@
     PG8_STAGE(PG8_SB(1, 0), cB + kstep, voffB); PG8_STAGE(PG8_SA(1, 0), cA + kstep, voffA); PG8_STAGE(PG8_SB(1, 1), cB + hstep + kstep, voffB);
     PG8_WAIT_V(6); PG8_BAR;
     for (;;) {
-        const bool has_next = S.next(ui + 1, nxt);
+        const bool has_next = S.next(ui + 1, nxt); nxt.idx = ui + 1;
         const char* nA = has_next ? (const char*)g.A + (size_t)nxt.pm * tstep : cA; const char* nB = has_next ? (const char*)g.Bt + (size_t)nxt.pn * tstep : cB;
         for (int t = 0; t < nt; t += 2) {
             const bool last = (t == nt - 2);
@@ -191,13 +193,13 @@
 
 struct EpiRowScale {
     static constexpr bool PERM = true;
-    bf16_t* O; int ldc; const float* rowss;
+    bf16_t* O; int ldc; const LAS float* rl;
     __device__ __forceinline__ void operator()(const f32x4 (&acc)[2][2][4][2], const Unit& u, int wr, int wc, int fr, int fq) const {
         const int row0 = u.pm * BM + wr * 64 + fr, col0 = u.pn * BM + wc * 32 + 8 * fq;
 #pragma unroll
         for (int ai = 0; ai < 2; ++ai)
 #pragma unroll
-            for (int m = 0; m < 4; ++m) { const int row = row0 + ai * HALF + m * 16; const float rs = rsqrtf(sum16(rowss + (size_t)row * 16) * (1.0f / 1024.0f) + EPS);
+            for (int m = 0; m < 4; ++m) { const int row = row0 + ai * HALF + m * 16; const float rs = rl[u.idx * 256 + wr * 64 + fr + ai * HALF + m * 16];
                 bf16_t* rowp = O + (size_t)row * ldc + col0;
 #pragma unroll
                 for (int bj = 0; bj < 2; ++bj) { const f32x4 v0 = acc[ai][bj][m][0] * rs, v1 = acc[ai][bj][m][1] * rs;
@@ -207,17 +209,14 @@
 };
 struct EpiColScale {
     static constexpr bool PERM = true;
-    bf16_t* O; int ldc; const float* colss;
+    bf16_t* O; int ldc; const LAS float* rl;
     __device__ __forceinline__ void operator()(const f32x4 (&acc)[2][2][4][2], const Unit& u, int wr, int wc, int fr, int fq) const {
         const int row0 = u.pm * BM + wr * 64 + fr, col0 = u.pn * BM + wc * 32 + 8 * fq;
         f32x4 sc[2][2];
 #pragma unroll
         for (int bj = 0; bj < 2; ++bj)
 #pragma unroll
-            for (int n = 0; n < 2; ++n) { f32x4 s;
-#pragma unroll
-                for (int j = 0; j < 4; ++j) s[j] = sum16(colss + (size_t)(col0 + bj * HALF + 4 * n + j) * 16);
-                sc[bj][n] = (f32x4){rsqrtf(s[0] * (1.0f / 1024.0f) + EPS), rsqrtf(s[1] * (1.0f / 1024.0f) + EPS), rsqrtf(s[2] * (1.0f / 1024.0f) + EPS), rsqrtf(s[3] * (1.0f / 1024.0f) + EPS)}; }
+            for (int n = 0; n < 2; ++n) sc[bj][n] = *(const LAS f32x4*)(rl + u.idx * 256 + wc * 32 + 8 * fq + bj * HALF + 4 * n);
 #pragma unroll
         for (int ai = 0; ai < 2; ++ai)
 #pragma unroll
@@ -251,7 +250,7 @@
 };
 struct EpiResid {
     static constexpr bool PERM = true;
-    const float* base; float* out; bf16_t* xb; float* rowss;
+    bf16_t* xb; float* rowss;
     __device__ __forceinline__ void operator()(const f32x4 (&acc)[2][2][4][2], const Unit& u, int wr, int wc, int fr, int fq) const {
         const int row0 = u.pm * BM + wr * 64 + fr, col0 = u.pn * BM + wc * 32 + 8 * fq;
 #pragma unroll
@@ -260,16 +259,26 @@
             for (int m = 0; m < 4; ++m) { const int row = row0 + ai * HALF + m * 16; float ss = 0.f;
 #pragma unroll
                 for (int bj = 0; bj < 2; ++bj) { const size_t off = (size_t)row * D + col0 + bj * HALF;
-                    const f32x4 b0 = *(const f32x4*)(base + off), b1 = *(const f32x4*)(base + off + 4);
-                    const f32x4 v0 = acc[ai][bj][m][0] + b0, v1 = acc[ai][bj][m][1] + b1;
-                    *(f32x4*)(out + off) = v0; *(f32x4*)(out + off + 4) = v1;
-                    u32x4 w; w.x = cvt_pk_bf16(v0[0], v0[1]); w.y = cvt_pk_bf16(v0[2], v0[3]); w.z = cvt_pk_bf16(v1[0], v1[1]); w.w = cvt_pk_bf16(v1[2], v1[3]);
+                    float b[8], r[8]; unpack8(*(const u32x4*)(xb + off), b);
+                    const f32x4 v0 = acc[ai][bj][m][0], v1 = acc[ai][bj][m][1];
+#pragma unroll
+                    for (int j = 0; j < 4; ++j) { b[j] += v0[j]; b[4 + j] += v1[j]; }
+                    const u32x4 w = pack8(b);
                     *(u32x4*)(xb + off) = w;
-                    ss += v0[0] * v0[0] + v0[1] * v0[1] + v0[2] * v0[2] + v0[3] * v0[3] + v1[0] * v1[0] + v1[1] * v1[1] + v1[2] * v1[2] + v1[3] * v1[3]; }
+                    unpack8(w, r);
+#pragma unroll
+                    for (int j = 0; j < 8; ++j) ss += r[j] * r[j]; }
                 { const int ln = fr + 16 * fq; ss += shx(ss, 16, ln); ss += shx(ss, 32, ln); }
                 if (fq == 0) rowss[(size_t)row * 16 + u.pn * 4 + wc] = ss; }
     }
 };
+}
+
+template <class Sched> __device__ __forceinline__ void fill_rstd(LAS float* rl, const float* rowss, const Sched& S, bool by_col) {
+    const int tid = otid();
+    for (int e = tid; e < 8 * 256; e += NTHREADS) { pg8::Unit u; const int i = e >> 8;
+        if (S.next(i, u)) { const int r = (by_col ? u.pn : u.pm) * 256 + (e & 255); rl[e] = rsqrtf(sum16(rowss + (size_t)r * 16) * (1.0f / 1024.0f) + EPS); } }
+    __syncthreads();
 }
 
 __device__ __forceinline__ int win_srccol(int nd) {
@@ -333,19 +342,22 @@
     for (int row = blockIdx.x * 8 + (tid >> 6); row < MG; row += nw) {
         const float4* p = (const float4*)(xin + (size_t)row * D); float ss = 0.f;
 #pragma unroll
-        for (int i = 0; i < 4; ++i) { const float4 v = p[lane + 64 * i]; ss += v.x * v.x + v.y * v.y + v.z * v.z + v.w * v.w;
-            u32x2 w; w.x = cvt_pk_bf16(v.x, v.y); w.y = cvt_pk_bf16(v.z, v.w); *(u32x2*)(xb + (size_t)row * D + (lane + 64 * i) * 4) = w; }
+        for (int i = 0; i < 4; ++i) { const float4 v = p[lane + 64 * i];
+            u32x2 w; w.x = cvt_pk_bf16(v.x, v.y); w.y = cvt_pk_bf16(v.z, v.w); *(u32x2*)(xb + (size_t)row * D + (lane + 64 * i) * 4) = w;
+            const float a0 = bf_lo(w.x), a1 = bf_hi(w.x), a2 = bf_lo(w.y), a3 = bf_hi(w.y); ss += a0 * a0 + a1 * a1 + a2 * a2 + a3 * a3; }
         ss = wave_sum(ss, lane);
         if (lane < 16) rowss1[(size_t)row * 16 + lane] = lane == 0 ? ss : 0.f;
     }
 }
-__device__ __forceinline__ void phase_final(float* xo, const float* rowss1, const float* __restrict__ gfin) {
+__device__ __forceinline__ void phase_final(const bf16_t* __restrict__ xb, float* xo, const float* rowss1, const float* __restrict__ gfin) {
     const int tid = otid(), lane = tid & 63, nw = ogrid() * 8;
     for (int row = blockIdx.x * 8 + (tid >> 6); row < MG; row += nw) {
-        float4* p = (float4*)(xo + (size_t)row * D); const float rs = rsqrtf(sum16(rowss1 + (size_t)row * 16) * (1.0f / 1024.0f) + EPS);
-#pragma unroll
-        for (int i = 0; i < 4; ++i) { float4 v = p[lane + 64 * i]; const float4 g = ((const float4*)gfin)[lane + 64 * i];
-            v.x *= rs * g.x; v.y *= rs * g.y; v.z *= rs * g.z; v.w *= rs * g.w; p[lane + 64 * i] = v; }
+        const float rs = rsqrtf(sum16(rowss1 + (size_t)row * 16) * (1.0f / 1024.0f) + EPS);
+#pragma unroll
+        for (int i = 0; i < 2; ++i) { const int c8 = (lane + 64 * i) * 8; float x[8]; unpack8(*(const u32x4*)(xb + (size_t)row * D + c8), x);
+            const f32x4 g0 = *(const f32x4*)(gfin + c8), g1 = *(const f32x4*)(gfin + c8 + 4);
+            *(f32x4*)(xo + (size_t)row * D + c8) = (f32x4){x[0] * rs * g0[0], x[1] * rs * g0[1], x[2] * rs * g0[2], x[3] * rs * g0[3]};
+            *(f32x4*)(xo + (size_t)row * D + c8 + 4) = (f32x4){x[4] * rs * g1[0], x[5] * rs * g1[1], x[6] * rs * g1[2], x[7] * rs * g1[3]}; }
     }
 }
 __device__ __forceinline__ float gelu_tanh(float x) { const float y = 1.5957691216057308f * (x + 0.044715f * x * x * x); return x / (1.0f + __expf(-y)); }
@@ -463,11 +475,15 @@
 }
 
 constexpr int KT_STRIDE = 136;
-__device__ __forceinline__ void r1_item(const bf16_t* __restrict__ projT, float* stloc, const float* __restrict__ cosT, const float* __restrict__ sinT, float lgf2, float lgb2, int item, int seqlen, LAS unsigned char* lds) {
+__device__ __forceinline__ void r1_item(const bf16_t* __restrict__ projT, bf16_t* stloc, const float* __restrict__ cosT, const float* __restrict__ sinT, float lgf2, float lgb2, int item, int seqlen, LAS unsigned char* lds) {
     const int tid = otid(), w = __builtin_amdgcn_readfirstlane(tid >> 6), lane = tid & 63, c = lane & 31, hh = lane >> 5;
     const int ch = item >> 2, h = item & 3, tok0 = ch * 128, pos0 = tok0 % seqlen;
     LAS bf16_t* KTf = (LAS bf16_t*)lds; LAS bf16_t* KTb = (LAS bf16_t*)(lds + 128 * KT_STRIDE * 2);
     const float scale = 0.08838834764831845f;
+    bf16x8 af[8];
+    { const bf16_t* vp = projT + (size_t)(1024 + h * 256 + 32 * w + c) * MG + tok0 + 8 * hh;
+#pragma unroll
+      for (int s = 0; s < 8; ++s) af[s] = *(const bf16x8*)(vp + 16 * s); }
 #pragma unroll
     for (int it = 0; it < 2; ++it) {
         const int id = tid + NTHREADS * it, d = id >> 4, t8 = id & 15;
@@ -486,71 +502,63 @@
         *(LAS u32x4*)(KTb + d * KT_STRIDE + 8 * t8) = pack8(b1); *(LAS u32x4*)(KTb + (d + 64) * KT_STRIDE + 8 * t8) = pack8(b2);
     }
     __syncthreads();
-    bf16x8 af[8];
-    { const bf16_t* vp = projT + (size_t)(1024 + h * 256 + 32 * w + c) * MG + tok0 + 8 * hh;
-#pragma unroll
-      for (int s = 0; s < 8; ++s) af[s] = *(const bf16x8*)(vp + 16 * s); }
 #pragma unroll
     for (int dir = 0; dir < 2; ++dir) {
         LAS bf16_t* KT = dir ? KTb : KTf;
-        float* dst = stloc + ((size_t)(ch * 4 + h) * 2 + dir) * 32768;
+        bf16_t* dst = stloc + ((size_t)(ch * 4 + h) * 2 + dir) * 32768;
 #pragma unroll
         for (int ct = 0; ct < 4; ++ct) {
             f32x16 acc = zero16();
 #pragma unroll
             for (int s = 0; s < 8; ++s) { const bf16x8 bfr = *(const LAS bf16x8*)(KT + (32 * ct + c) * KT_STRIDE + 16 * s + 8 * hh); acc = mfma32(af[s], bfr, acc); }
 #pragma unroll
-            for (int rg = 0; rg < 16; ++rg) { const int dv = 32 * w + (rg & 3) + 8 * (rg >> 2) + 4 * hh; dst[dv * 128 + 32 * ct + c] = acc[rg]; }
+            for (int rg = 0; rg < 16; ++rg) { const int dv = 32 * w + (rg & 3) + 8 * (rg >> 2) + 4 * hh; dst[dv * 128 + 32 * ct + c] = (bf16_t)(cvt_pk_bf16(acc[rg], 0.f) & 0xffffu); }
         }
     }
     __syncthreads();
 }
 
-__device__ __forceinline__ void phase_scan(const float* __restrict__ stloc, bf16_t* st, const float* __restrict__ decf, const float* __restrict__ decb, int seqlen) {
+__device__ __forceinline__ void phase_scan(const bf16_t* __restrict__ stloc, bf16_t* st, const float* __restrict__ decf, const float* __restrict__ decb, int seqlen) {
     const int gt = blockIdx.x * NTHREADS + otid(), nth = ogrid() * NTHREADS;
+    constexpr size_t CSTR = (size_t)4 * 2 * 32768;
     if (seqlen == 4096) {
-        constexpr int NCH = 32, NTASK = 4 * 4 * 2 * 8192;
-        for (int id0 = gt; id0 < NTASK; id0 += 2 * nth) {
-            size_t base[2]; int dirs[2]; float cd[2]; bool ok[2];
-#pragma unroll
-            for (int k = 0; k < 2; ++k) { const int id = id0 + k * nth; ok[k] = id < NTASK; const int idc = ok[k] ? id : id0;
-                const int e4 = idc & 8191, dir = (idc >> 13) & 1, h = (idc >> 14) & 3, seq = idc >> 16;
-                const float x = dir ? decb[h] : decf[h]; cd[k] = exp2f(-128.0f * log1pf(expf(-x)) * 1.4426950408889634f);
-                dirs[k] = dir; base[k] = ((size_t)(seq * NCH * 4 + h) * 2 + dir) * 32768 + (size_t)e4 * 4; }
+        constexpr int NCH = 32, NTASK = 4 * 4 * 2 * 4096;
+        for (int id = gt; id < NTASK; id += nth) {
+            const int e8 = id & 4095, dir = (id >> 12) & 1, h = (id >> 13) & 3, seq = id >> 15;
+            const float x = dir ? decb[h] : decf[h]; const float cd = exp2f(-128.0f * log1pf(expf(-x)) * 1.4426950408889634f);
+            const size_t base = ((size_t)(seq * NCH * 4 + h) * 2 + dir) * 32768 + (size_t)e8 * 8;
             float zz = 0.f; asm volatile("" : "+v"(zz));
-            f32x4 S[2] = {(f32x4){zz, zz, zz, zz}, (f32x4){zz, zz, zz, zz}};
-            for (int i0 = 0; i0 < NCH; i0 += 4) {
-                f32x4 loc[2][4];
-#pragma unroll
-                for (int k = 0; k < 2; ++k)
-#pragma unroll
-                    for (int j = 0; j < 4; ++j) { const int ci = dirs[k] ? (NCH - 1 - (i0 + j)) : (i0 + j); loc[k][j] = *(const f32x4*)(stloc + base[k] + (size_t)ci * (4 * 2 * 32768)); }
-#pragma unroll
-                for (int j = 0; j < 4; ++j)
-#pragma unroll
-                    for (int k = 0; k < 2; ++k) { const int ci = dirs[k] ? (NCH - 1 - (i0 + j)) : (i0 + j);
-                        u32x2 wv; wv.x = cvt_pk_bf16(S[k][0], S[k][1]); wv.y = cvt_pk_bf16(S[k][2], S[k][3]);
-                        if (ok[k]) *(u32x2*)(st + base[k] + (size_t)ci * (4 * 2 * 32768)) = wv;
-                        S[k] = S[k] * cd[k] + loc[k][j]; }
+            float S[8];
+#pragma unroll
+            for (int j = 0; j < 8; ++j) S[j] = zz;
+            for (int i0 = 0; i0 < NCH; i0 += 8) {
+                u32x4 loc[8];
+#pragma unroll
+                for (int j = 0; j < 8; ++j) { const int ci = dir ? (NCH - 1 - (i0 + j)) : (i0 + j); loc[j] = *(const u32x4*)(stloc + base + (size_t)ci * CSTR); }
+#pragma unroll
+                for (int j = 0; j < 8; ++j) { const int ci = dir ? (NCH - 1 - (i0 + j)) : (i0 + j);
+                    *(u32x4*)(st + base + (size_t)ci * CSTR) = pack8(S);
+                    float lf[8]; unpack8(loc[j], lf);
+#pragma unroll
+                    for (int k = 0; k < 8; ++k) S[k] = S[k] * cd + lf[k]; }
             }
         }
     } else {
         constexpr int NCH = 128, NTASK = 4 * 2 * 16384;
-        typedef float f32x2 __attribute__((ext_vector_type(2)));
         for (int id = gt; id < NTASK; id += nth) {
             const int e2 = id & 16383, dir = (id >> 14) & 1, h = (id >> 15) & 3;
             const float x = dir ? decb[h] : decf[h]; const float cd = exp2f(-128.0f * log1pf(expf(-x)) * 1.4426950408889634f);
             const size_t base = ((size_t)h * 2 + dir) * 32768 + (size_t)e2 * 2;
             float zz = 0.f; asm volatile("" : "+v"(zz));
-            f32x2 S = (f32x2){zz, zz};
+            float S0 = zz, S1 = zz;
             for (int i0 = 0; i0 < NCH; i0 += 8) {
-                f32x2 loc[8];
-#pragma unroll
-                for (int j = 0; j < 8; ++j) { const int ci = dir ? (NCH - 1 - (i0 + j)) : (i0 + j); loc[j] = *(const f32x2*)(stloc + base + (size_t)ci * (4 * 2 * 32768)); }
+                unsigned loc[8];
+#pragma unroll
+                for (int j = 0; j < 8; ++j) { const int ci = dir ? (NCH - 1 - (i0 + j)) : (i0 + j); loc[j] = *(const unsigned*)(stloc + base + (size_t)ci * CSTR); }
 #pragma unroll
                 for (int j = 0; j < 8; ++j) { const int ci = dir ? (NCH - 1 - (i0 + j)) : (i0 + j);
-                    *(unsigned*)(st + base + (size_t)ci * (4 * 2 * 32768)) = cvt_pk_bf16(S[0], S[1]);
-                    S = S * cd + loc[j]; }
+                    *(unsigned*)(st + base + (size_t)ci * CSTR) = cvt_pk_bf16(S0, S1);
+                    S0 = S0 * cd + bf_lo(loc[j]); S1 = S1 * cd + bf_hi(loc[j]); }
             }
         }
     }
@@ -566,6 +574,10 @@
     LAS float* stat = (LAS float*)(lds + 104448);
     LAS bf16_t* Ol = (LAS bf16_t*)lds;
     const float scale = 0.08838834764831845f;
+    bf16x8 asb[8], asf[8], avt[8];
+    const size_t stb0 = ((size_t)(ch * 4 + h) * 2) * 32768 + (size_t)(32 * w + c) * 128 + 8 * hh;
+#pragma unroll
+    for (int s = 0; s < 8; ++s) asb[s] = *(const bf16x8*)(st + stb0 + 32768 + 16 * s);
 #pragma unroll
     for (int it = 0; it < 2; ++it) {
         const int id = tid + NTHREADS * it, t = id >> 3, d8 = (id & 7) * 8;
@@ -585,14 +597,12 @@
     }
     __syncthreads();
     { const int kt = w >> 1;
-      bf16x8 kf[8];
-#pragma unroll
-      for (int s = 0; s < 8; ++s) kf[s] = *(const LAS bf16x8*)(Kl + (32 * kt + c) * KT_STRIDE + 16 * s + 8 * hh);
 #pragma unroll
       for (int q2 = 0; q2 < 2; ++q2) { const int tqt = 2 * (w & 1) + q2;
           f32x16 x = zero16();
 #pragma unroll
-          for (int s = 0; s < 8; ++s) { const bf16x8 qf = *(const LAS bf16x8*)(Ql + (32 * tqt + c) * KT_STRIDE + 16 * s + 8 * hh); x = mfma32(kf[s], qf, x); }
+          for (int s = 0; s < 8; ++s) { const bf16x8 kf = *(const LAS bf16x8*)(Kl + (32 * kt + c) * KT_STRIDE + 16 * s + 8 * hh);
+              const bf16x8 qf = *(const LAS bf16x8*)(Ql + (32 * tqt + c) * KT_STRIDE + 16 * s + 8 * hh); x = mfma32(kf, qf, x); }
           const int n = 32 * tqt + c;
 #pragma unroll
           for (int g4 = 0; g4 < 4; ++g4) { float pv[4];
@@ -605,24 +615,25 @@
     f32x16 acc[4];
 #pragma unroll
     for (int q = 0; q < 4; ++q) acc[q] = zero16();
-    const size_t stb = ((size_t)(ch * 4 + h) * 2) * 32768 + (size_t)(32 * w + c) * 128 + 8 * hh;
-#pragma unroll
-    for (int s = 0; s < 8; ++s) { const bf16x8 a = *(const bf16x8*)(st + stb + 32768 + 16 * s);
+    { const bf16_t* vp0 = projT + (size_t)(1024 + h * 256 + 32 * w + c) * MG + tok0 + 8 * hh;
+#pragma unroll
+      for (int s = 0; s < 8; ++s) { asf[s] = *(const bf16x8*)(st + stb0 + 16 * s); avt[s] = *(const bf16x8*)(vp0 + 16 * s); } }
+#pragma unroll
+    for (int s = 0; s < 8; ++s) { const bf16x8 a = asb[s];
 #pragma unroll
         for (int q = 0; q < 4; ++q) { const bf16x8 b = *(const LAS bf16x8*)(Ql + (32 * q + c) * KT_STRIDE + 16 * s + 8 * hh); acc[q] = mfma32(a, b, acc[q]); } }
 #pragma unroll
     for (int q = 0; q < 4; ++q) { const int n = 32 * q + c; const float f = exp2f((float)(128 - n) * lgb2 - (float)(n + 1) * lgf2); acc[q] *= f; }
 #pragma unroll
-    for (int s = 0; s < 8; ++s) { const bf16x8 a = *(const bf16x8*)(st + stb + 16 * s);
+    for (int s = 0; s < 8; ++s) { const bf16x8 a = asf[s];
 #pragma unroll
         for (int q = 0; q < 4; ++q) { const bf16x8 b = *(const LAS bf16x8*)(Ql + (32 * q + c) * KT_STRIDE + 16 * s + 8 * hh); acc[q] = mfma32(a, b, acc[q]); } }
 #pragma unroll
     for (int q = 0; q < 4; ++q) { const int n = 32 * q + c; const float f = exp2f((float)(n + 1) * lgf2); acc[q] *= f; }
-    { const bf16_t* vp = projT + (size_t)(1024 + h * 256 + 32 * w + c) * MG + tok0 + 8 * hh;
-#pragma unroll
-      for (int s = 0; s < 8; ++s) { const bf16x8 a = *(const bf16x8*)(vp + 16 * s);
-#pragma unroll
-          for (int q = 0; q < 4; ++q) { const bf16x8 b = *(const LAS bf16x8*)(Pl + (32 * q + c) * KT_STRIDE + 16 * s + 8 * hh); acc[q] = mfma32(a, b, acc[q]); } } }
+#pragma unroll
+    for (int s = 0; s < 8; ++s) { const bf16x8 a = avt[s];
+#pragma unroll
+        for (int q = 0; q < 4; ++q) { const bf16x8 b = *(const LAS bf16x8*)(Pl + (32 * q + c) * KT_STRIDE + 16 * s + 8 * hh); acc[q] = mfma32(a, b, acc[q]); } }
 #pragma unroll
     for (int q = 0; q < 4; ++q) { float s1 = 0.f, s2 = 0.f;
 #pragma unroll
@@ -738,18 +749,20 @@
         for (int l = 0; l < DEPTH; ++l) {
             const size_t wl = WS_W + (size_t)l * W_LAYER;
             { pg8::Gemm g{WSP(bf16_t, WS_XB), WSP(const bf16_t, wl + W_IN_OFF), MG, NPROJ, D}; pg8::StaticOrder S; S.init(MG, NPROJ, G, bid);
-              pg8::EpiRowScale E{WSP(bf16_t, WS_PROJ), NPROJ, WSP(float, WS_ROWSS1)}; pg8::gemm_phase(lds, g, S, E); }
+              LAS float* rl = (LAS float*)(lds + LDS_RSTD_OFF); fill_rstd(rl, WSP(float, WS_ROWSS1), S, false);
+              pg8::EpiRowScale E{WSP(bf16_t, WS_PROJ), NPROJ, rl}; pg8::gemm_phase(lds, g, S, E); }
             { pg8::Gemm g{WSP(const bf16_t, wl + W_IN_OFF + (size_t)NPROJ * D * 2), WSP(bf16_t, WS_XB), NPT, MG, D}; pg8::StaticOrder S; S.init(NPT, MG, G, bid);
-              pg8::EpiColScale E{WSP(bf16_t, WS_PROJT), MG, WSP(float, WS_ROWSS1)}; pg8::gemm_phase(lds, g, S, E); }
+              LAS float* rl = (LAS float*)(lds + LDS_RSTD_OFF); fill_rstd(rl, WSP(float, WS_ROWSS1), S, true);
+              pg8::EpiColScale E{WSP(bf16_t, WS_PROJT), MG, rl}; pg8::gemm_phase(lds, g, S, E); }
             XBAR();
             { { const int tid = otid(), wv = __builtin_amdgcn_readfirstlane(tid >> 6), ln = tid & 63;
                 for (int it = bid * 8 + wv; it < 2048; it += G * 8) na_item(WSP(bf16_t, WS_PROJ), WSP(bf16_t, WS_PROJT), WSP(bf16_t, WS_A), P.na_rel_bias + (size_t)l * 8 * 465, it, seqlen, lds, wv, ln);
                 __syncthreads(); }
               for (int it = bid; it < 512; it += G) { const int h = it & 3;
                   const float* tab = WSP(const float, WS_LG2) + (l * 4 + h) * 2; const float lgf2 = tab[0], lgb2 = tab[1];
-                  r1_item(WSP(bf16_t, WS_PROJT), WSP(float, WS_STLOC), WSP(float, WS_COST), WSP(float, WS_SINT), lgf2, lgb2, it, seqlen, lds); } }
+                  r1_item(WSP(bf16_t, WS_PROJT), WSP(bf16_t, WS_STLOC), WSP(float, WS_COST), WSP(float, WS_SINT), lgf2, lgb2, it, seqlen, lds); } }
             XBAR();
-            phase_scan(WSP(float, WS_STLOC), WSP(bf16_t, WS_ST), P.dec_f + l * 4, P.dec_b + l * 4, seqlen);
+            phase_scan(WSP(bf16_t, WS_STLOC), WSP(bf16_t, WS_ST), P.dec_f + l * 4, P.dec_b + l * 4, seqlen);
             XBAR();
             for (int it = bid; it < 512; it += G) { const int h = it & 3;
                 const float* tab = WSP(const float, WS_LG2) + (l * 4 + h) * 2; const float lgf2 = tab[0], lgb2 = tab[1];
@@ -761,18 +774,19 @@
               pg8::EpiGate E{WSP(bf16_t, WS_PROJ) + 4096, WSP(bf16_t, WS_TMP), WSP(bf16_t, WS_MIXED)}; pg8::gemm_phase(lds, g, S, E); }
             XBAR();
             { pg8::Gemm g{WSP(bf16_t, WS_MIXED), WSP(const bf16_t, wl + W_O_OFF), MG, D, D}; pg8::StaticOrder S; S.init(MG, D, G, bid);
-              pg8::EpiResid E{l == 0 ? xin : xo, xo, WSP(bf16_t, WS_XB), WSP(float, WS_ROWSS2)}; pg8::gemm_phase(lds, g, S, E); }
+              pg8::EpiResid E{WSP(bf16_t, WS_XB), WSP(float, WS_ROWSS2)}; pg8::gemm_phase(lds, g, S, E); }
             XBAR();
             { pg8::Gemm g{WSP(bf16_t, WS_XB), WSP(const bf16_t, wl + W_UP_OFF), MG, DFF2, D}; pg8::StaticOrder S; S.init(MG, DFF2, G, bid);
-              pg8::EpiRowScale E{WSP(bf16_t, WS_PROJ), DFF2, WSP(float, WS_ROWSS2)}; pg8::gemm_phase(lds, g, S, E); }
+              LAS float* rl = (LAS float*)(lds + LDS_RSTD_OFF); fill_rstd(rl, WSP(float, WS_ROWSS2), S, false);
+              pg8::EpiRowScale E{WSP(bf16_t, WS_PROJ), DFF2, rl}; pg8::gemm_phase(lds, g, S, E); }
             XBAR();
             phase_convact(WSP(bf16_t, WS_PROJ), WSP(bf16_t, WS_STLOC), P.conv_w + (size_t)l * 3 * DFF2, seqlen, WSP(float, WS_ROWSS2));
             XBAR();
             { pg8::Gemm g{WSP(bf16_t, WS_STLOC), WSP(const bf16_t, wl + W_D_OFF), MG, D, DFF}; pg8::StaticOrder S; S.init(MG, D, G, bid);
-              pg8::EpiResid E{xo, xo, WSP(bf16_t, WS_XB), WSP(float, WS_ROWSS1)}; pg8::gemm_phase(lds, g, S, E); }
+              pg8::EpiResid E{WSP(bf16_t, WS_XB), WSP(float, WS_ROWSS1)}; pg8::gemm_phase(lds, g, S, E); }
             XBAR();
         }
-        phase_final(xo, WSP(float, WS_ROWSS1), P.norm_final_g);
+        phase_final(WSP(bf16_t, WS_XB), xo, WSP(float, WS_ROWSS1), P.norm_final_g);
         XBAR();
     }
 }
```
